# Kernel tuning notes

Hardware: AMD Instinct MI355X
Metric: run time of the kernel (lower is better)

## Reference

```python
"""Hybrid parallel-head-group backbone for a diffusion / flow-matching generator over latent tokens.

Each of DEPTH layers is a single adaLN-modulated pre-RMSNorm mixer sub-layer whose mixing width
(2 * D_MODEL) is split into two parallel head groups that read the same normalised input:
  * Fourier group (FNet): Re(2-D DFT over (positions, 64 channels)) per channel group, linear map, SiLU gate
  * SSD group (Mamba-2): centred depthwise conv on x/B/C, bidirectional chunked SSD scan (separate
    dt/A per direction), D skip, SiLU gate with grouped gated RMSNorm
Both come from ONE combined input projection and are concatenated into ONE output projection.
Context tokens are an un-noised prefix using the same weights, modulated by c_ctx; they read only
context; latent scans start from the final context scan state of the same direction.

Inputs:  x (BATCH, SEQ, D_MODEL), c (BATCH, D_MODEL), ctx (BATCH, CTX_LEN, D_MODEL), c_ctx (D_MODEL,)
         plus per-layer weights stacked along a leading DEPTH axis.
Output:  latent stream (BATCH, SEQ, D_MODEL) after the final RMSNorm.
"""
import jax, jax.numpy as jnp
from jax import lax
import numpy as np

D_MODEL = 1024
BATCH = 8
SEQ = 2048
DEPTH = 4

CTX_LEN = 256
GRID_W = 64
EXPAND = 2
D_INNER = EXPAND * D_MODEL
D_FOURIER = D_INNER // 4
FOURIER_GROUP = 64
N_FOURIER_GROUPS = D_FOURIER // FOURIER_GROUP
D_SSD = D_INNER - D_FOURIER
SSD_HEAD_DIM = 64
N_SSD_HEADS = D_SSD // SSD_HEAD_DIM
N_BC_GROUPS = 4
HEADS_PER_GROUP = N_SSD_HEADS // N_BC_GROUPS
D_STATE = 128
CONV_K = 3
CONV_CH = D_SSD + 2 * N_BC_GROUPS * D_STATE
CHUNK = 128
D_PROJ = 2 * D_FOURIER + D_SSD + CONV_CH + 2 * N_SSD_HEADS
PROJ_SPLITS = (D_FOURIER, 2 * D_FOURIER, 2 * D_FOURIER + D_SSD, 2 * D_FOURIER + D_SSD + CONV_CH)
EPS = 1e-6


def rmsnorm(x, w):
    xf = x.astype(jnp.float32)
    xf = xf * lax.rsqrt(jnp.mean(xf * xf, axis=-1, keepdims=True) + EPS)
    return xf.astype(x.dtype) * w


def segsum(a):
    cum = jnp.cumsum(a, axis=-1)
    diff = cum[..., :, None] - cum[..., None, :]
    t = a.shape[-1]
    mask = jnp.tril(jnp.ones((t, t), dtype=bool))
    return jnp.where(mask, diff, -jnp.inf)


def ssd_chunked(x, dt, A, B, C, h0):
    """Chunked SSD scan (Mamba-2 state-space duality) with initial state.
    x (b,l,g,r,p), dt (b,l,g,r), A (g,r) negative, B/C (b,l,g,n), h0 (b,g,r,p,n).
    Returns y (b,l,g,r,p) and final state (b,g,r,p,n)."""
    bsz, length, g, r, p = x.shape
    n = B.shape[-1]
    nc = length // CHUNK
    xc = (x * dt[..., None]).reshape(bsz, nc, CHUNK, g, r, p)
    bc = B.reshape(bsz, nc, CHUNK, g, n)
    cc = C.reshape(bsz, nc, CHUNK, g, n)
    a = (dt * A).reshape(bsz, nc, CHUNK, g, r).transpose(0, 3, 4, 1, 2)
    a_cum = jnp.cumsum(a, axis=-1)
    lmat = jnp.exp(segsum(a))
    cb = jnp.einsum('bclgn,bcsgn->bgcls', cc, bc)
    y_diag = jnp.einsum('bgcls,bgrcls,bcsgrp->bclgrp', cb, lmat, xc)
    decay_states = jnp.exp(a_cum[..., -1:] - a_cum)
    states = jnp.einsum('bcsgn,bgrcs,bcsgrp->bcgrpn', bc, decay_states, xc)
    states = jnp.concatenate([h0[:, None], states], axis=1)
    chunk_a = jnp.pad(a_cum[..., -1], ((0, 0), (0, 0), (0, 0), (1, 0)))
    decay_chunk = jnp.exp(segsum(chunk_a))
    new_states = jnp.einsum('bgrzc,bcgrpn->bzgrpn', decay_chunk, states)
    prev_states, h_final = new_states[:, :-1], new_states[:, -1]
    y_off = jnp.einsum('bclgn,bcgrpn,bgrcl->bclgrp', cc, prev_states, jnp.exp(a_cum))
    y = (y_diag + y_off).reshape(bsz, length, g, r, p)
    return y, h_final


def depthwise_conv_grid(u, w, bias, rows, cols):
    bsz, length, ch = u.shape
    img = u.reshape(bsz, rows, cols, ch)
    out = lax.conv_general_dilated(img, w[:, :, None, :], window_strides=(1, 1), padding='SAME',
                                   dimension_numbers=('NHWC', 'HWIO', 'NHWC'), feature_group_count=ch)
    return jax.nn.silu(out.reshape(bsz, length, ch) + bias)


def fourier_mixer(u, zf, w_f, b_f):
    bsz, length, _ = u.shape
    uf = u.astype(jnp.float32).reshape(bsz, length, N_FOURIER_GROUPS, FOURIER_GROUP)
    mixed = jnp.fft.fft2(uf, axes=(1, 3), norm='ortho').real.reshape(bsz, length, D_FOURIER)
    mixed = mixed.astype(u.dtype) @ w_f + b_f
    return mixed * jax.nn.silu(zf)


def ssd_mixer(xbc, dt_raw, zs, dt_bias, a_log, d_skip, norm_w, h0_f, h0_b):
    bsz, length, _ = xbc.shape
    f32 = jnp.float32
    g, r, p, n = N_BC_GROUPS, HEADS_PER_GROUP, SSD_HEAD_DIM, D_STATE
    xs, bm, cm = jnp.split(xbc.astype(f32), [D_SSD, D_SSD + g * n], axis=-1)
    xs = xs.reshape(bsz, length, g, r, p)
    bm = bm.reshape(bsz, length, g, n)
    cm = cm.reshape(bsz, length, g, n)
    dt = jax.nn.softplus(dt_raw.astype(f32).reshape(bsz, length, 2, N_SSD_HEADS) + dt_bias.astype(f32))
    A = -jnp.exp(a_log.astype(f32)).reshape(2, g, r)
    dt_f = dt[:, :, 0].reshape(bsz, length, g, r)
    dt_b = dt[:, :, 1].reshape(bsz, length, g, r)
    flip = lambda t: jnp.flip(t, axis=1)
    y_f, h_f = ssd_chunked(xs, dt_f, A[0], bm, cm, h0_f)
    y_b, h_b = ssd_chunked(flip(xs), flip(dt_b), A[1], flip(bm), flip(cm), h0_b)
    y = y_f + flip(y_b) + d_skip.astype(f32).reshape(g, r)[:, :, None] * xs
    gated = y.reshape(bsz, length, g, r * p) * jax.nn.silu(zs.astype(f32)).reshape(bsz, length, g, r * p)
    gated = gated * lax.rsqrt(jnp.mean(gated * gated, axis=-1, keepdims=True) + EPS)
    out = gated.reshape(bsz, length, D_SSD).astype(zs.dtype) * norm_w
    return out, h_f, h_b


def token_mixer(h, rows, cols, w_in, conv_w, conv_b, dt_bias, a_log, d_skip, ssd_norm_w,
                w_fourier, b_fourier, h0_f, h0_b):
    u, zf, zs, xbc, dt_raw = jnp.split(h @ w_in, PROJ_SPLITS, axis=-1)
    four = fourier_mixer(u, zf, w_fourier, b_fourier)
    xbc = depthwise_conv_grid(xbc, conv_w, conv_b, rows, cols)
    ssd, h_f, h_b = ssd_mixer(xbc, dt_raw, zs, dt_bias, a_log, d_skip, ssd_norm_w, h0_f, h0_b)
    return jnp.concatenate([four, ssd], axis=-1), h_f, h_b


def setup_inputs(seed: int = 0) -> dict:
    key = jax.random.key(seed)
    ks = jax.random.split(key, 20)
    f32 = jnp.float32
    nrm = lambda k, shape, s: jax.random.normal(k, shape, f32) * s
    dt0 = jnp.exp(jax.random.uniform(ks[9], (DEPTH, 2, N_SSD_HEADS), f32,
                                     minval=np.log(1e-3), maxval=np.log(1e-1)))
    return {
        "x": nrm(ks[0], (BATCH, SEQ, D_MODEL), 1.0),
        "c": nrm(ks[1], (BATCH, D_MODEL), 1.0),
        "ctx": nrm(ks[2], (BATCH, CTX_LEN, D_MODEL), 1.0),
        "c_ctx": nrm(ks[3], (D_MODEL,), 1.0),
        "norm_w": 1.0 + nrm(ks[4], (DEPTH, D_MODEL), 0.05),
        "w_ada": nrm(ks[5], (DEPTH, D_MODEL, 3 * D_MODEL), 0.5 * D_MODEL ** -0.5),
        "b_ada": nrm(ks[6], (DEPTH, 3 * D_MODEL), 0.02),
        "w_in": nrm(ks[7], (DEPTH, D_MODEL, D_PROJ), D_MODEL ** -0.5),
        "conv_w": nrm(ks[8], (DEPTH, CONV_K, CONV_K, CONV_CH), 1.0 / CONV_K),
        "conv_b": nrm(ks[10], (DEPTH, CONV_CH), 0.02),
        "dt_bias": dt0 + jnp.log(-jnp.expm1(-dt0)),
        "a_log": jnp.log(jax.random.uniform(ks[11], (DEPTH, 2, N_SSD_HEADS), f32, minval=1.0, maxval=16.0)),
        "d_skip": 1.0 + nrm(ks[12], (DEPTH, N_SSD_HEADS), 0.1),
        "ssd_norm_w": 1.0 + nrm(ks[13], (DEPTH, D_SSD), 0.05),
        "w_fourier": nrm(ks[14], (DEPTH, D_FOURIER, D_FOURIER), D_FOURIER ** -0.5),
        "b_fourier": nrm(ks[15], (DEPTH, D_FOURIER), 0.02),
        "w_out": nrm(ks[16], (DEPTH, D_INNER, D_MODEL), D_INNER ** -0.5),
        "final_norm_w": 1.0 + nrm(ks[17], (D_MODEL,), 0.05),
    }


def reference(x, c, ctx, c_ctx, norm_w, w_ada, b_ada, w_in, conv_w, conv_b, dt_bias, a_log, d_skip,
              ssd_norm_w, w_fourier, b_fourier, w_out, final_norm_w):
    bsz, seq_len, _ = x.shape
    ctx_len = ctx.shape[1]
    rows = seq_len // GRID_W
    zeros_state = jnp.zeros((bsz, N_BC_GROUPS, HEADS_PER_GROUP, SSD_HEAD_DIM, D_STATE), jnp.float32)
    silu_c = jax.nn.silu(c)
    silu_cc = jax.nn.silu(c_ctx)
    for i in range(DEPTH):
        mod = silu_c @ w_ada[i] + b_ada[i]
        shift, scale, gate = jnp.split(mod, 3, axis=-1)
        mod_c = silu_cc @ w_ada[i] + b_ada[i]
        shift_c, scale_c, gate_c = jnp.split(mod_c, 3, axis=-1)
        layer = (w_in[i], conv_w[i], conv_b[i], dt_bias[i], a_log[i], d_skip[i], ssd_norm_w[i],
                 w_fourier[i], b_fourier[i])
        hc = rmsnorm(ctx, norm_w[i]) * (1.0 + scale_c) + shift_c
        ctx_mix, h_f, h_b = token_mixer(hc, 1, ctx_len, *layer, zeros_state, zeros_state)
        hx = rmsnorm(x, norm_w[i]) * (1.0 + scale[:, None]) + shift[:, None]
        x_mix, _, _ = token_mixer(hx, rows, GRID_W, *layer, h_f, h_b)
        x = x + gate[:, None] * (x_mix @ w_out[i])
        if i < DEPTH - 1:
            ctx = ctx + gate_c * (ctx_mix @ w_out[i])
    return rmsnorm(x, final_norm_w)
```

## Files before the change

### kernel.hip

```cpp
#include <hip/hip_runtime.h>
#include <hip/hip_cooperative_groups.h>
#include <cstdio>
#include <cstdint>
namespace cg = cooperative_groups;

typedef unsigned short bf16_t;
typedef short bf16x8 __attribute__((ext_vector_type(8)));
typedef float f32x4 __attribute__((ext_vector_type(4)));
typedef unsigned u32x4 __attribute__((ext_vector_type(4)));
typedef unsigned u32x2 __attribute__((ext_vector_type(2)));

constexpr int DM = 1024, NB = 8, SEQ = 2048, DEPTH = 4, CTXL = 256, GRIDW = 64;
constexpr int DF = 512, DSSD = 1536, NH = 24, NG = 4, HPG = 6, DSTATE = 128, HD = 64;
constexpr int CONVCH = 2560, DPROJ = 5168;
constexpr int MLAT = NB * SEQ, MCTX = NB * CTXL, MTOT = MLAT + MCTX;
constexpr int PJ = 4608;
constexpr int PJ_ZF = 0, PJ_ZS = 512, PJ_XS = 2048, PJ_B = 3584, PJ_C = 4096;
constexpr int N1 = 4864;
constexpr int NDT = 48;
constexpr float EPS = 1e-6f;
constexpr int NT = 512;
constexpr int LDS_BYTES = 147456 + 1024;

constexpr size_t al256(size_t x) { return (x + 255) & ~(size_t)255; }
constexpr size_t WS_CTL  = 0;
constexpr size_t WS_MOD  = 65536;
constexpr size_t WS_XC   = al256(WS_MOD + (size_t)DEPTH * 9 * 3072 * 4);
constexpr size_t WS_H    = al256(WS_XC + (size_t)MCTX * DM * 4);
constexpr size_t WS_STASH= al256(WS_H + (size_t)MTOT * DM * 2);
constexpr size_t WS_PROJ = al256(WS_STASH + (size_t)MTOT * DSSD * 2);
constexpr size_t WS_UT   = al256(WS_PROJ + (size_t)MTOT * PJ * 2);
constexpr size_t WS_DT   = al256(WS_UT + (size_t)MTOT * 512 * 2);
constexpr size_t WS_W1   = al256(WS_DT + (size_t)MTOT * NDT * 4);
constexpr size_t WS_WU   = al256(WS_W1 + (size_t)N1 * DM * 2);
constexpr size_t WS_WO   = al256(WS_WU + (size_t)512 * DM * 2);
constexpr size_t WS_WF   = al256(WS_WO + (size_t)DM * 2048 * 2);
constexpr size_t WS_DFT  = al256(WS_WF + (size_t)2 * 512 * 1024 * 2);
constexpr size_t WS_DFTC = al256(WS_DFT + (size_t)2048 * 2048 * 2);
constexpr size_t WS_RSQ  = al256(WS_DFTC + (size_t)256 * 256 * 2);
constexpr size_t WS_END  = al256(WS_RSQ + (size_t)MTOT * 4 * 4);
static_assert(WS_END <= (size_t)338690048, "workspace map exceeds 4 x the largest tensor");

struct Params {
    const float *x, *c, *ctx, *c_ctx, *norm_w, *w_ada, *b_ada, *w_in, *conv_w, *conv_b, *dt_bias, *a_log, *d_skip, *ssd_norm_w, *w_fourier, *b_fourier, *w_out, *final_norm_w;
    float* out; unsigned char* ws;
    int ph_lo, ph_hi;
    int wv;
    int fuse_final;
};

typedef __bf16 bf16v2_t __attribute__((ext_vector_type(2)));
typedef float f32x2_t __attribute__((ext_vector_type(2)));
__device__ __forceinline__ unsigned pk2(float lo, float hi) { return __builtin_bit_cast(unsigned, __builtin_convertvector((f32x2_t){lo, hi}, bf16v2_t)); }
__device__ __forceinline__ unsigned f2bf(float f) { return pk2(f, 0.f) & 0xffffu; }
__device__ __forceinline__ float bf2f(unsigned h) { return __builtin_bit_cast(float, h << 16); }
__device__ __forceinline__ float bf2f_hi(unsigned w) { return __builtin_bit_cast(float, w & 0xffff0000u); }
extern "C" __device__ float fmul1(float, float) __asm("llvm.amdgcn.fmul.legacy");
__device__ __forceinline__ float fadd1(float a, float b) { float r; asm("v_add_f32_e32 %0, %1, %2" : "=v"(r) : "v"(a), "v"(b)); return r; }
__device__ __forceinline__ float silu_f(float v) { return v * __builtin_amdgcn_rcpf(1.f + __expf(-v)); }
__device__ __forceinline__ float softplus_f(float v) { return v > 15.f ? v : __logf(1.f + __expf(v)); }
__device__ __forceinline__ int opaque_i(int x) { asm volatile("" : "+v"(x)); return x; }
__device__ __forceinline__ int lane_id() { int l; asm volatile("v_mbcnt_lo_u32_b32 %0, -1, 0\n\tv_mbcnt_hi_u32_b32 %0, -1, %0" : "=v"(l)); return l; }
__device__ __forceinline__ float shx(float v, int o, int lane) { return __int_as_float(__builtin_amdgcn_ds_bpermute((lane ^ o) << 2, __float_as_int(v))); }
__device__ __forceinline__ float shup(float v, int o, int lane) { return __int_as_float(__builtin_amdgcn_ds_bpermute((lane - o) << 2, __float_as_int(v))); }
__device__ __forceinline__ float rdl(float v, int l) { return __int_as_float(__builtin_amdgcn_readlane(__float_as_int(v), l)); }
#define ST16_WT(p_, v_) asm volatile("global_store_dwordx4 %0, %1, off sc1\n\ts_nop 1" :: "v"(p_), "v"(v_) : "memory")
#define ST8_WT(p_, v_)  asm volatile("global_store_dwordx2 %0, %1, off sc1\n\ts_nop 1" :: "v"(p_), "v"(v_) : "memory")
#define TIDX_W(wv_) opaque_i(((wv_) << 6) | lane_id())
#define TIDX TIDX_W(p.wv)
__device__ __forceinline__ float wave_sum(float v, int lane) {
#pragma unroll
    for (int o = 1; o < 64; o <<= 1) v += shx(v, o, lane);
    return v;
}

__device__ __forceinline__ void ph_mod(const Params& p, unsigned char* smem, int bid, int G) {
    float (*s)[DM] = (float (*)[DM])smem;
    float* red = (float*)(smem + 9 * DM * 4);
    const int tid = TIDX, jj = tid & 63, kq = tid >> 6;
    const int nitems = DEPTH * (3072 / 64);
    if (bid >= nitems) return;
    { float cv[18];
#pragma unroll
      for (int q = 0; q < 18; ++q) { const int e = tid + NT * q, r = e / DM, k = e % DM; cv[q] = r < 8 ? p.c[r * DM + k] : p.c_ctx[k]; }
#pragma unroll
      for (int q = 0; q < 18; ++q) { const int e = tid + NT * q; s[e / DM][e % DM] = silu_f(cv[q]); } }
    __syncthreads();
    float* mod = (float*)(p.ws + WS_MOD);
    const int lane = tid & 63, kk = lane >> 4, c4 = lane & 15;
    for (int it = bid; it < nitems; it += G) {
        const int i = it / 48;
        f32x4 acc4[9];
#pragma unroll
        for (int r = 0; r < 9; ++r) acc4[r] = (f32x4){0.f, 0.f, 0.f, 0.f};
        const int kb = kq * 128 + 32 * kk;
        const float* w = p.w_ada + ((size_t)i * DM + kb) * 3072 + (it % 48) * 64 + 4 * c4;
        for (int t0 = 0; t0 < 32; t0 += 8) {
            f32x4 wv[8];
#pragma unroll
            for (int t = 0; t < 8; ++t) wv[t] = *(const f32x4*)(w + (size_t)(t0 + t) * 3072);
#pragma unroll
            for (int r = 0; r < 9; ++r) { const f32x4 sa = *(const f32x4*)&s[r][kb + t0], sb = *(const f32x4*)&s[r][kb + t0 + 4];
                acc4[r] += wv[0] * sa.x + wv[1] * sa.y + wv[2] * sa.z + wv[3] * sa.w + wv[4] * sb.x + wv[5] * sb.y + wv[6] * sb.z + wv[7] * sb.w; } }
#pragma unroll
        for (int o = 16; o < 64; o <<= 1)
#pragma unroll
            for (int r = 0; r < 9; ++r) { acc4[r].x += shx(acc4[r].x, o, lane); acc4[r].y += shx(acc4[r].y, o, lane); acc4[r].z += shx(acc4[r].z, o, lane); acc4[r].w += shx(acc4[r].w, o, lane); }
        if (kk == 0) {
#pragma unroll
            for (int r = 0; r < 9; ++r) *(f32x4*)&red[(kq * 9 + r) * 64 + 4 * c4] = acc4[r]; }

        __syncthreads();
        for (int e = tid; e < 9 * 64; e += NT) { const int r = e / 64, c = e % 64; float v = 0.f;
#pragma unroll
            for (int q = 0; q < 8; ++q) v += red[(q * 9 + r) * 64 + c];
            const int jc = (it % 48) * 64 + c; mod[((size_t)i * 9 + r) * 3072 + jc] = v + p.b_ada[i * 3072 + jc]; }
        __syncthreads();
    }
}

__device__ __forceinline__ void ph_dftgen(const Params& p, int bid, int G) {
    bf16_t* D = (bf16_t*)(p.ws + WS_DFT); bf16_t* Dc = (bf16_t*)(p.ws + WS_DFTC);
    const size_t n1 = (size_t)2048 * 2048 / 2, n2 = (size_t)256 * 256 / 2;
    for (size_t e = (size_t)bid * NT + TIDX; e < n1 + n2; e += (size_t)G * NT) {
        if (e < n1) { const int row = (int)(e / 1024), l = (int)(e % 1024) * 2; const int k = (row & 1023) + 1;
            const float a0 = 2.f * ((k * l) & 2047) / 2048.f, a1 = 2.f * ((k * (l + 1)) & 2047) / 2048.f;
            ((unsigned*)D)[e] = row >= 1024 ? pk2(sinpif(a0), sinpif(a1)) : pk2(cospif(a0), cospif(a1)); }
        else { const size_t e2 = e - n1; const int row = (int)(e2 / 128), l = (int)(e2 % 128) * 2; const int k = (row & 127) + 1;
            const float a0 = 2.f * ((k * l) & 255) / 256.f, a1 = 2.f * ((k * (l + 1)) & 255) / 256.f;
            ((unsigned*)Dc)[e2] = row >= 128 ? pk2(sinpif(a0), sinpif(a1)) : pk2(cospif(a0), cospif(a1)); }
    }
}
__device__ __forceinline__ void ph_dft_row0(const Params& p, int cw, int ncw) {
    const int lane = TIDX & 63; const bf16_t* ut = (const bf16_t*)(p.ws + WS_UT); bf16_t* pq = (bf16_t*)(p.ws + WS_H);
    for (int it = cw * 4; it < NB * 512; it += ncw * 4) {
        u32x4 v[4][4];
#pragma unroll
        for (int u = 0; u < 4; ++u)
#pragma unroll
            for (int q = 0; q < 4; ++q) v[u][q] = *(const u32x4*)(ut + (size_t)(it + u) * SEQ + (lane + 64 * q) * 8);
        float a[4];
#pragma unroll
        for (int u = 0; u < 4; ++u) { float t = 0.f;
#pragma unroll
            for (int q = 0; q < 4; ++q) { const u32x4 w = v[u][q]; t += bf2f(w.x & 0xffffu) + bf2f_hi(w.x) + bf2f(w.y & 0xffffu) + bf2f_hi(w.y) + bf2f(w.z & 0xffffu) + bf2f_hi(w.z) + bf2f(w.w & 0xffffu) + bf2f_hi(w.w); }
            a[u] = t; }
#pragma unroll
        for (int o = 1; o < 64; o <<= 1) {
#pragma unroll
            for (int u = 0; u < 4; ++u) a[u] += shx(a[u], o, lane); }
        if (lane < 4) { const int n = it + lane; const float av = (lane == 0 ? a[0] : lane == 1 ? a[1] : lane == 2 ? a[2] : a[3]) * 0.00276213586f;
            bf16_t* q = pq + (size_t)((n >> 9) * SEQ) * 1024 + (n & 511); q[0] = (bf16_t)f2bf(av); q[512] = 0; }
    }
    for (int it = cw * 4; it < NB * 512; it += ncw * 4) {
        u32x2 v[4];
#pragma unroll
        for (int u = 0; u < 4; ++u) v[u] = *(const u32x2*)(ut + (size_t)NB * 512 * SEQ + (size_t)(it + u) * CTXL + lane * 4);
        float a[4];
#pragma unroll
        for (int u = 0; u < 4; ++u) a[u] = bf2f(v[u].x & 0xffffu) + bf2f_hi(v[u].x) + bf2f(v[u].y & 0xffffu) + bf2f_hi(v[u].y);
#pragma unroll
        for (int o = 1; o < 64; o <<= 1) {
#pragma unroll
            for (int u = 0; u < 4; ++u) a[u] += shx(a[u], o, lane); }
        if (lane < 4) { const int n = it + lane; const float av = (lane == 0 ? a[0] : lane == 1 ? a[1] : lane == 2 ? a[2] : a[3]) * 0.0078125f;
            bf16_t* q = pq + (size_t)(MLAT + (n >> 9) * CTXL) * 1024 + (n & 511); q[0] = (bf16_t)f2bf(av); q[512] = 0; }
    }
}

__device__ __forceinline__ void transpose_wide(const float* src, int ldn, int c0, int nvalid, bf16_t* dst, int K, int tk, int tn, unsigned char* smem, int wv) {
    __attribute__((address_space(3))) float* t = (__attribute__((address_space(3))) float*)((__attribute__((address_space(3))) unsigned char*)smem + 20480);
    const int tid = TIDX_W(wv);
    float v[32];
#pragma unroll
    for (int q = 0; q < 32; ++q) { const int e = tid + NT * q, kk = e >> 8, nn = e & 255, n = tn * 256 + nn; v[q] = (n < nvalid) ? src[(size_t)(tk * 64 + kk) * ldn + c0 + n] : 0.f; }
#pragma unroll
    for (int q = 0; q < 32; ++q) { const int e = tid + NT * q; t[(e >> 8) * 257 + (e & 255)] = v[q]; }
    __syncthreads();
#pragma unroll
    for (int q = 0; q < 4; ++q) { const int e = tid + NT * q, nn = e & 255, c = e >> 8;
        const __attribute__((address_space(3))) float* s = t + (8 * c) * 257 + nn;
        u32x4 o; o.x = pk2(s[0], s[257]); o.y = pk2(s[2 * 257], s[3 * 257]); o.z = pk2(s[4 * 257], s[5 * 257]); o.w = pk2(s[6 * 257], s[7 * 257]);
        *(u32x4*)(dst + (size_t)(tn * 256 + nn) * K + tk * 64 + 8 * c) = o; }
    __syncthreads();
}
__device__ __forceinline__ void ph_convert(const Params& p, unsigned char* smem, int layer, int parts, int bid, int G) {
    float (*t)[65] = (float (*)[65])smem;
    float* cs = (float*)(smem + 64 * 65 * 4); float* sn = cs + 64;
    const float* w_in = p.w_in + (size_t)layer * DM * DPROJ;
    const float* w_out = p.w_out + (size_t)layer * 2048 * DM;
    const float* w_f = p.w_fourier + (size_t)layer * 512 * 512;
    bf16_t* W1 = (bf16_t*)(p.ws + WS_W1); bf16_t* WU = (bf16_t*)(p.ws + WS_WU); bf16_t* WO = (bf16_t*)(p.ws + WS_WO); bf16_t* WF = (bf16_t*)(p.ws + WS_WF) + (size_t)(layer & 1) * 512 * 1024;
    if (bid < 0) return;
    if (TIDX < 64) { cs[TIDX] = cospif(2.f * TIDX / 64.f); sn[TIDX] = sinpif(2.f * TIDX / 64.f); }
    __syncthreads();
    constexpr int T1 = (DM / 64) * (N1 / 256), TO = (2048 / 64) * (DM / 256), TU = (DM / 64) * (512 / 256), TFp = 8 * 8;
    for (int it = bid; it < T1 + TO + TU + TFp; it += G) {
        int r = it;
        { const int cls = r < T1 ? 0 : r < T1 + TO ? 1 : r < T1 + TO + TU ? 0 : 2; if (!((parts >> cls) & 1)) continue; }
        if (r < T1) { transpose_wide(w_in, DPROJ, 512, PJ + NDT, W1, DM, r / (N1 / 256), r % (N1 / 256), smem, p.wv); continue; } r -= T1;
        if (r < TO) { transpose_wide(w_out, DM, 0, DM, WO, 2048, r / (DM / 256), r % (DM / 256), smem, p.wv); continue; } r -= TO;
        if (r < TU) { transpose_wide(w_in, DPROJ, 0, 512, WU, DM, r / 2, r % 2, smem, p.wv); continue; } r -= TU;
        { const int g = r / 8, nb = r % 8, tid = TIDX;
          { float tv[8];
#pragma unroll
            for (int q = 0; q < 8; ++q) { const int e = tid + NT * q; tv[q] = w_f[(size_t)(g * 64 + e / 64) * 512 + nb * 64 + e % 64]; }
#pragma unroll
            for (int q = 0; q < 8; ++q) { const int e = tid + NT * q; t[e / 64][e % 64] = tv[q]; } }
          __syncthreads();
          for (int e = tid; e < 64 * 64; e += NT) { const int m = e % 64, nn = e / 64;
              float ac = 0.f, as = 0.f; int idx = 0;
#pragma unroll 8
              for (int cc = 0; cc < 64; ++cc) { const float tv = t[cc][nn]; ac += tv * cs[idx]; as -= tv * sn[idx]; idx = (idx + m) & 63; }
              bf16_t* wq = WF + (size_t)(nb * 64 + nn) * 1024 + g * 64 + m; wq[0] = (bf16_t)f2bf(ac); wq[512] = (bf16_t)f2bf(as); }
          __syncthreads(); }
    }
}

__device__ __forceinline__ void ph_norm(const Params& p, int layer, int bid, int G) {
    const int tid = TIDX, lane = tid & 63; const int gw = bid * 8 + (tid >> 6), NGW = G * 8;
    const float* mod = (const float*)(p.ws + WS_MOD) + (size_t)layer * 9 * 3072;
    const float* nw = p.norm_w + layer * DM;
    bf16_t* H = (bf16_t*)(p.ws + WS_H);
    constexpr int RB = 3;
    for (int r0 = gw * RB; r0 < MTOT; r0 += NGW * RB) {
        const float* src[RB]; int rr[RB]; f32x4 v[RB][4]; float ss[RB];
#pragma unroll
        for (int u = 0; u < RB; ++u) { const int row = r0 + u;
            if (row < MLAT) { src[u] = (layer == 0 ? p.x : p.out) + (size_t)row * DM; rr[u] = row / SEQ; }
            else { src[u] = (layer == 0 ? p.ctx : (const float*)(p.ws + WS_XC)) + (size_t)(row - MLAT) * DM; rr[u] = 8; } }
#pragma unroll
        for (int u = 0; u < RB; ++u)
#pragma unroll
            for (int j = 0; j < 4; ++j) v[u][j] = *(const f32x4*)(src[u] + j * 256 + lane * 4);
#pragma unroll
        for (int u = 0; u < RB; ++u) { float a = 0.f;
#pragma unroll
            for (int j = 0; j < 4; ++j) a += v[u][j].x * v[u][j].x + v[u][j].y * v[u][j].y + v[u][j].z * v[u][j].z + v[u][j].w * v[u][j].w;
            ss[u] = a; }
#pragma unroll
        for (int o = 1; o < 64; o <<= 1) {
#pragma unroll
            for (int u = 0; u < RB; ++u) ss[u] += shx(ss[u], o, lane); }
#pragma unroll
        for (int u = 0; u < RB; ++u) { const float rinv = rsqrtf(ss[u] * (1.f / DM) + EPS); const float* sh = mod + rr[u] * 3072; const float* sc = sh + 1024;
#pragma unroll
            for (int j = 0; j < 4; ++j) { const int c = j * 256 + lane * 4;
                const f32x4 w = *(const f32x4*)(nw + c), s1 = *(const f32x4*)(sc + c), s0 = *(const f32x4*)(sh + c);
                const float o0 = v[u][j].x * rinv * w.x * (1.f + s1.x) + s0.x, o1 = v[u][j].y * rinv * w.y * (1.f + s1.y) + s0.y;
                const float o2 = v[u][j].z * rinv * w.z * (1.f + s1.z) + s0.z, o3 = v[u][j].w * rinv * w.w * (1.f + s1.w) + s0.w;
                u32x2 o; o.x = pk2(o0, o1); o.y = pk2(o2, o3);
                *(u32x2*)(H + (size_t)(r0 + u) * DM + c) = o; } }
    }
}

constexpr int CW_PANEL = 8320;
namespace pg8 {
#define PG8_LAS __attribute__((address_space(3)))
constexpr int BM = 256, BK = 64, HALF = 128, HTB = HALF * BK * 2  , STAGE_BYTES = 8 * HTB, NXCD = 8, WGM = 8;
constexpr int EPI_LDS = STAGE_BYTES, EPI_WAVE = 2048;
__host__ __device__ __forceinline__ int lds_byte(int r, int c) { const int st = (r >> 4) * 2 + (c >> 5), rr = r & 15, cc = c & 31, ob = rr * 64 + cc * 2; return st * 1024 + (ob ^ (((ob >> 9) & 1) << 5)); }
__host__ __device__ __forceinline__ void stage_rc(int b, int& R, int& C) { const int st = b / 1024, sb = b % 1024, swz = sb ^ (((sb >> 9) & 1) << 5); R = (st >> 1) * 16 + swz / 64; C = (st & 1) * 32 + (swz % 64) / 2; }
__host__ __device__ __forceinline__ int perm32(int rho) { const int n = rho >> 4, i = rho & 15; return 8 * (i >> 2) + 4 * n + (i & 3); }

struct Unit { int pm, pn; };
struct Gemm { const bf16_t* A; const bf16_t* Bt; int lda, ldb, K; };

struct StaticOrder {
    int nM, nN, nwg, G, c, pm0;
    __host__ __device__ void init(int M, int N, int G_, int c_, int pm0_ = 0) { nM = M / BM; nN = N / BM; nwg = nM * nN; G = G_; c = c_; pm0 = pm0_; }
    __host__ __device__ bool next(int i, Unit& u) const {
        const long L = (long)i * G + c; if (L >= nwg) return false;
        int wgid = (int)L; { const int q = nwg / NXCD, r = nwg % NXCD, xcd = wgid % NXCD, off = wgid / NXCD; wgid = (xcd < r ? xcd * (q + 1) : r * (q + 1) + (xcd - r) * q) + off; }
        const int nig = WGM * nN, gid = wgid / nig, fm = gid * WGM, gsz = (nM - fm) < WGM ? (nM - fm) : WGM;
        u.pm = pm0 + fm + ((wgid % nig) % gsz); u.pn = (wgid % nig) / gsz; return true;
    }
};
__device__ __forceinline__ unsigned cvt_pk_bf16(float lo, float hi) { unsigned r; asm volatile("v_cvt_pk_bf16_f32 %0, %1, %2" : "=v"(r) : "v"(lo), "v"(hi)); return r; }

template <class Epi>
__device__ __forceinline__ void gemm_phase(PG8_LAS unsigned char* lds, const Gemm g, const StaticOrder& S, const Epi& E, int wv) {
    const int tid = TIDX_W(wv), wid = __builtin_amdgcn_readfirstlane(tid >> 6), lane = tid & 63, wr = wid >> 2, wc = wid & 3, fr = lane & 15, fq = lane >> 4;
    const int K = g.K, nt = K / BK;
    unsigned voffA[2], voffB[2];
#pragma unroll
    for (int i = 0; i < 2; ++i) { int R, C; stage_rc(tid * 16 + i * 8192, R, C); const int Rb = Epi::PERM ? ((R >> 5) * 64 + perm32(R & 31)) : R;
        voffA[i] = (unsigned)(R * g.lda + C) * 2u; voffB[i] = (unsigned)(Rb * g.ldb + C) * 2u; }
    const size_t kstep = (size_t)(BK * 2);
    const size_t hstepA = (size_t)HALF * g.lda * 2, hstepB = (size_t)(Epi::PERM ? 32 : HALF) * g.ldb * 2;
    const size_t tstepA = 2 * hstepA, tstepB = (size_t)BM * g.ldb * 2;
    const unsigned ldsw = (unsigned)wid * 1024u;
    const int aoff = lds_byte(wr * 64 + fr, fq * 8), boff = lds_byte(wc * 32 + fr, fq * 8);
#define PG8_SA(b, h) (((b) * 2 + (h)) * HTB)
#define PG8_SB(b, h) ((4 + (b) * 2 + (h)) * HTB)
#define PG8_STAGE(bufoff, gbase, voff) do { _Pragma("unroll") for (int _i = 0; _i < 2; ++_i) \
        __builtin_amdgcn_global_load_lds((const unsigned*)((const char*)(gbase) + (voff)[_i]), (PG8_LAS unsigned*)(lds + (bufoff) + ldsw + _i * 8192), 16, 0, 0); } while (0)
#define PG8_LDA(dst, b, h) do { _Pragma("unroll") for (int m = 0; m < 4; ++m) _Pragma("unroll") for (int k = 0; k < 2; ++k) dst[m][k] = *(const PG8_LAS bf16x8*)(lds + PG8_SA(b, h) + aoff + m * 2048 + k * 1024); } while (0)
#define PG8_LDB(dst, b, h) do { _Pragma("unroll") for (int n = 0; n < 2; ++n) _Pragma("unroll") for (int k = 0; k < 2; ++k) dst[n][k] = *(const PG8_LAS bf16x8*)(lds + PG8_SB(b, h) + boff + n * 2048 + k * 1024); } while (0)
#define PG8_MMA(ai, bj, At, Bt) do { __builtin_amdgcn_s_setprio(1); _Pragma("unroll") for (int m = 0; m < 4; ++m) _Pragma("unroll") for (int n = 0; n < 2; ++n) _Pragma("unroll") for (int k = 0; k < 2; ++k) \
        acc[ai][bj][m][n] = __builtin_amdgcn_mfma_f32_16x16x32_bf16(Bt[n][k], At[m][k], acc[ai][bj][m][n], 0, 0, 0); __builtin_amdgcn_s_setprio(0); } while (0)
#define PG8_WAIT_V(n) asm volatile("s_waitcnt vmcnt(" #n ")" ::: "memory")
#define PG8_WAIT_L(n) asm volatile("s_waitcnt lgkmcnt(" #n ")" ::: "memory")
#define PG8_BAR __builtin_amdgcn_s_barrier()
#define PG8_SCHED __builtin_amdgcn_sched_barrier(0)
    Unit cur, nxt; int ui = 0;
    if (!S.next(0, cur)) return;
    f32x4 acc[2][2][4][2];
#pragma unroll
    for (int a = 0; a < 2; ++a)
#pragma unroll
        for (int b = 0; b < 2; ++b)
#pragma unroll
            for (int m = 0; m < 4; ++m)
#pragma unroll
                for (int n = 0; n < 2; ++n) acc[a][b][m][n] = (f32x4){0.f, 0.f, 0.f, 0.f};
    bf16x8 At[4][2], B0[2][2], B1[2][2];
    const char* cA = (const char*)g.A + (size_t)cur.pm * tstepA; const char* cB = (const char*)g.Bt + (size_t)cur.pn * tstepB;
    PG8_STAGE(PG8_SB(0, 0), cB, voffB); PG8_STAGE(PG8_SB(0, 1), cB + hstepB, voffB); PG8_STAGE(PG8_SA(0, 0), cA, voffA); PG8_STAGE(PG8_SA(0, 1), cA + hstepA, voffA);
    if (wr == 1) PG8_BAR;
    PG8_WAIT_V(2); PG8_BAR;
    PG8_STAGE(PG8_SB(1, 0), cB + kstep, voffB); PG8_STAGE(PG8_SA(1, 0), cA + kstep, voffA); PG8_STAGE(PG8_SB(1, 1), cB + hstepB + kstep, voffB);
    PG8_WAIT_V(6); PG8_BAR;
    for (;;) {
        const bool has_next = S.next(ui + 1, nxt);
        const char* nA = has_next ? (const char*)g.A + (size_t)nxt.pm * tstepA : cA; const char* nB = has_next ? (const char*)g.Bt + (size_t)nxt.pn * tstepB : cB;
        for (int t = 0; t < nt; t += 2) {
            const bool last = (t == nt - 2);
            const char* a1 = cA + (size_t)(t + 1) * kstep;
            const char* a2 = last ? nA : cA + (size_t)(t + 2) * kstep; const char* b2 = last ? nB : cB + (size_t)(t + 2) * kstep;
            const char* a3 = a2 + kstep; const char* b3 = b2 + kstep;
            PG8_LDB(B0, 0, 0); PG8_LDB(B1, 0, 1); PG8_SCHED; PG8_LDA(At, 0, 0); PG8_STAGE(PG8_SA(1, 1), a1 + hstepA, voffA);
            PG8_WAIT_V(8); PG8_WAIT_L(0); PG8_BAR; PG8_MMA(0, 0, At, B0); PG8_MMA(0, 1, At, B1); PG8_BAR; PG8_SCHED;
            PG8_LDA(At, 0, 1); PG8_STAGE(PG8_SB(0, 0), b2, voffB); PG8_STAGE(PG8_SB(0, 1), b2 + hstepB, voffB); PG8_STAGE(PG8_SA(0, 0), a2, voffA);
            PG8_WAIT_V(8); PG8_WAIT_L(0); PG8_BAR; PG8_MMA(1, 0, At, B0); PG8_MMA(1, 1, At, B1); PG8_BAR; PG8_SCHED;
            PG8_LDB(B0, 1, 0); PG8_LDB(B1, 1, 1); PG8_SCHED; PG8_LDA(At, 1, 0); PG8_STAGE(PG8_SA(0, 1), a2 + hstepA, voffA);
            PG8_WAIT_V(8); PG8_WAIT_L(0); PG8_BAR; PG8_MMA(0, 0, At, B0); PG8_MMA(0, 1, At, B1); PG8_BAR; PG8_SCHED;
            PG8_LDA(At, 1, 1); PG8_STAGE(PG8_SB(1, 0), b3, voffB); PG8_STAGE(PG8_SB(1, 1), b3 + hstepB, voffB); PG8_STAGE(PG8_SA(1, 0), a3, voffA);
            PG8_WAIT_V(8); PG8_WAIT_L(0); PG8_BAR; PG8_MMA(1, 0, At, B0); PG8_MMA(1, 1, At, B1); PG8_BAR; PG8_SCHED;
        }
        if (wr == 0) PG8_BAR;
        E(acc, cur, wr, wc, lane_id(), lds + EPI_LDS + wid * EPI_WAVE);
        if (!has_next) break;
#pragma unroll
        for (int a = 0; a < 2; ++a)
#pragma unroll
            for (int b = 0; b < 2; ++b)
#pragma unroll
                for (int m = 0; m < 4; ++m)
#pragma unroll
                    for (int n = 0; n < 2; ++n) acc[a][b][m][n] = (f32x4){0.f, 0.f, 0.f, 0.f};
        cur = nxt; cA = nA; cB = nB; ++ui;
        if (wr == 1) PG8_BAR;
    }
    PG8_WAIT_V(0);
    PG8_BAR;
#undef PG8_SA
#undef PG8_SB
#undef PG8_STAGE
#undef PG8_LDA
#undef PG8_LDB
#undef PG8_MMA
#undef PG8_WAIT_V
#undef PG8_WAIT_L
#undef PG8_BAR
#undef PG8_SCHED
}
typedef f32x4 AccT[2][2][4][2];
__device__ __forceinline__ void xp32_w(PG8_LAS unsigned char* xl, int fr, int c, const f32x4& v) { *(PG8_LAS f32x4*)(xl + fr * 128 + (((c ^ fr) & 7) << 4)) = v; }
__device__ __forceinline__ f32x4 xp32_r(const PG8_LAS unsigned char* xl, int r, int c) { return *(const PG8_LAS f32x4*)(xl + r * 128 + (((c ^ r) & 7) << 4)); }
__device__ __forceinline__ void xpw(PG8_LAS unsigned char* xl, int lane, const u32x4& w0, const u32x4& w1, u32x4& o0, u32x4& o1) {
    const int fr = lane & 15, fq = lane >> 4, t8 = lane >> 3, c8 = lane & 7;
    *(PG8_LAS u32x4*)(xl + fr * 128 + (((fq ^ fr) & 7) << 4)) = w0; *(PG8_LAS u32x4*)(xl + fr * 128 + ((((4 + fq) ^ fr) & 7) << 4)) = w1;
    const PG8_LAS unsigned char* rp = xl + t8 * 128 + (((c8 ^ t8) & 7) << 4);
    o0 = *(const PG8_LAS u32x4*)rp; o1 = *(const PG8_LAS u32x4*)(rp + 1024);
}
__device__ __forceinline__ void xpw_rev(PG8_LAS unsigned char* xl, int lane, const u32x4& w0, const u32x4& w1, u32x4& o0, u32x4& o1) {
    const int fr = lane & 15, fq = lane >> 4, t8 = lane >> 3, c8 = lane & 7;
    PG8_LAS unsigned char* wp = xl + t8 * 128 + (((c8 ^ t8) & 7) << 4);
    *(PG8_LAS u32x4*)wp = w0; *(PG8_LAS u32x4*)(wp + 1024) = w1;
    o0 = *(const PG8_LAS u32x4*)(xl + fr * 128 + (((fq ^ fr) & 7) << 4)); o1 = *(const PG8_LAS u32x4*)(xl + fr * 128 + ((((4 + fq) ^ fr) & 7) << 4));
}
__device__ __forceinline__ u32x4 pack8(const f32x4& v0, const f32x4& v1) { u32x4 w; w.x = cvt_pk_bf16(v0[0], v0[1]); w.y = cvt_pk_bf16(v0[2], v0[3]); w.z = cvt_pk_bf16(v1[0], v1[1]); w.w = cvt_pk_bf16(v1[2], v1[3]); return w; }

struct EpiProj { static constexpr bool PERM = true; bf16_t* proj; float* dt;
    __device__ __forceinline__ void operator()(const AccT& acc, const Unit& u, int wr, int wc, int lane, PG8_LAS unsigned char* xl) const {
        if (u.pn * BM >= PJ) {
            const int fr = lane & 15, fq = lane >> 4, row0 = u.pm * BM + wr * 64 + fr;
            if (wc == 0) {
#pragma unroll
                for (int ai = 0; ai < 2; ++ai)
#pragma unroll
                    for (int m = 0; m < 4; ++m) { float* q = dt + (size_t)(row0 + ai * HALF + m * 16) * NDT + 8 * fq; *(f32x4*)q = acc[ai][0][m][0]; *(f32x4*)(q + 4) = acc[ai][0][m][1];
                        if (fq < 2) { *(f32x4*)(q + 32) = acc[ai][1][m][0]; *(f32x4*)(q + 36) = acc[ai][1][m][1]; } }
            }
            return;
        }
        const int t8 = lane >> 3, c8 = lane & 7;
        bf16_t* q0 = proj + (size_t)(u.pm * BM + wr * 64 + t8) * PJ + u.pn * BM + wc * 64 + 8 * c8;
#pragma unroll
        for (int ai = 0; ai < 2; ++ai)
#pragma unroll
            for (int m = 0; m < 4; ++m) { u32x4 o0, o1;
                xpw(xl, lane, pack8(acc[ai][0][m][0], acc[ai][0][m][1]), pack8(acc[ai][1][m][0], acc[ai][1][m][1]), o0, o1);
                bf16_t* q = q0 + (size_t)(ai * HALF + 16 * m) * PJ;
                { bf16_t* q1 = q + (size_t)8 * PJ;
                  ST16_WT(q, o0); ST16_WT(q1, o1); } }
    } };
struct EpiUt { static constexpr bool PERM = true; bf16_t* ut;
    __device__ __forceinline__ void operator()(const AccT& acc, const Unit& u, int wr, int wc, int lane, PG8_LAS unsigned char* xl) const {
        const int t8 = lane >> 3, c8 = lane & 7;
        const int gc0 = u.pm * BM + wr * 64 + t8, tok = u.pn * BM + wc * 64 + 8 * c8;
        bf16_t* qb; int ld;
        if (tok < MLAT) { const int b = tok / SEQ, l = tok % SEQ; qb = ut + (size_t)b * 512 * SEQ + l; ld = SEQ; }
        else { const int t = tok - MLAT, b = t / CTXL, l = t % CTXL; qb = ut + (size_t)NB * 512 * SEQ + (size_t)b * 512 * CTXL + l; ld = CTXL; }
#pragma unroll
        for (int ai = 0; ai < 2; ++ai)
#pragma unroll
            for (int m = 0; m < 4; ++m) { u32x4 o0, o1;
                xpw(xl, lane, pack8(acc[ai][0][m][0], acc[ai][0][m][1]), pack8(acc[ai][1][m][0], acc[ai][1][m][1]), o0, o1);
                const int gc = gc0 + ai * HALF + 16 * m;
                *(u32x4*)(qb + (size_t)gc * ld) = o0; *(u32x4*)(qb + (size_t)(gc + 8) * ld) = o1; }
    } };
struct EpiPQ { static constexpr bool PERM = true; bf16_t* pq; int rowbase, L; float scale;
    __device__ __forceinline__ void operator()(const AccT& acc, const Unit& u, int wr, int wc, int lane, PG8_LAS unsigned char* xl) const {
        const int t8 = lane >> 3, c8 = lane & 7;
        const int row0 = u.pm * BM + wr * 64 + t8, n = u.pn * BM + wc * 64 + 8 * c8, Lh = L >> 1;
        bf16_t* qn = pq + (size_t)(rowbase + (n >> 9) * L) * 1024 + (n & 511);
#pragma unroll
        for (int ai = 0; ai < 2; ++ai)
#pragma unroll
            for (int m = 0; m < 4; ++m) { u32x4 o[2];
                xpw(xl, lane, pack8(acc[ai][0][m][0] * scale, acc[ai][0][m][1] * scale), pack8(acc[ai][1][m][0] * scale, acc[ai][1][m][1] * scale), o[0], o[1]);
#pragma unroll
                for (int s_ = 0; s_ < 2; ++s_) { const int r = row0 + ai * HALF + 16 * m + 8 * s_, part = r >= Lh ? 1 : 0, k = r - part * Lh + 1;
                    bf16_t* q = qn + part * 512;
                    *(u32x4*)(q + (size_t)k * 1024) = o[s_];
                    if (k < Lh) { const unsigned sm = part ? 0x80008000u : 0u; u32x4 w = o[s_]; w.x ^= sm; w.y ^= sm; w.z ^= sm; w.w ^= sm;
                        *(u32x4*)(q + (size_t)(L - k) * 1024) = w; } } }
    } };
struct EpiFl { static constexpr bool PERM = true; bf16_t* proj; const float* bias;
    __device__ __forceinline__ void operator()(const AccT& acc, const Unit& u, int wr, int wc, int lane, PG8_LAS unsigned char* xl) const {
        const int fq = lane >> 4, t8 = lane >> 3, c8 = lane & 7;
        f32x4 bv[2][2];
#pragma unroll
        for (int bj = 0; bj < 2; ++bj)
#pragma unroll
            for (int n = 0; n < 2; ++n) bv[bj][n] = *(const f32x4*)(bias + u.pn * BM + wc * 64 + bj * 32 + 8 * fq + 4 * n);
        bf16_t* q0 = proj + (size_t)(u.pm * BM + wr * 64 + t8) * PJ + PJ_ZF + u.pn * BM + wc * 64 + 8 * c8;
#pragma unroll
        for (int ai = 0; ai < 2; ++ai) {
            u32x4 z[4][2];
#pragma unroll
            for (int m = 0; m < 4; ++m)
#pragma unroll
                for (int s_ = 0; s_ < 2; ++s_) z[m][s_] = *(const u32x4*)(q0 + (size_t)(ai * HALF + m * 16 + 8 * s_) * PJ);
#pragma unroll
            for (int m = 0; m < 4; ++m) { u32x4 zf[2], w[2], o0, o1;
                xpw_rev(xl, lane, z[m][0], z[m][1], zf[0], zf[1]);
#pragma unroll
                for (int bj = 0; bj < 2; ++bj) { const f32x4 v0 = acc[ai][bj][m][0] + bv[bj][0], v1 = acc[ai][bj][m][1] + bv[bj][1]; const u32x4 zz = zf[bj];
                    w[bj].x = cvt_pk_bf16(v0[0] * silu_f(bf2f(zz.x & 0xffffu)), v0[1] * silu_f(bf2f_hi(zz.x))); w[bj].y = cvt_pk_bf16(v0[2] * silu_f(bf2f(zz.y & 0xffffu)), v0[3] * silu_f(bf2f_hi(zz.y)));
                    w[bj].z = cvt_pk_bf16(v1[0] * silu_f(bf2f(zz.z & 0xffffu)), v1[1] * silu_f(bf2f_hi(zz.z))); w[bj].w = cvt_pk_bf16(v1[2] * silu_f(bf2f(zz.w & 0xffffu)), v1[3] * silu_f(bf2f_hi(zz.w))); }
                xpw(xl, lane, w[0], w[1], o0, o1);
                bf16_t* q = q0 + (size_t)(ai * HALF + m * 16) * PJ;
                *(u32x4*)q = o0; *(u32x4*)(q + (size_t)8 * PJ) = o1; }
            asm volatile("" ::: "memory"); }
    } };
struct EpiOut { static constexpr bool PERM = false; const float* xsrc; float* xdst; const float* csrc; float* cdst; const float* mod;
    __device__ __forceinline__ void operator()(const AccT& acc, const Unit& u, int wr, int wc, int lane, PG8_LAS unsigned char* xl) const {
        const int fr = lane & 15, fq = lane >> 4, t8 = lane >> 3, c8 = lane & 7;
        const int row0 = u.pm * BM + wr * 64 + t8, col0 = u.pn * BM + wc * 32 + 4 * c8;
        const bool lat = u.pm < MLAT / BM;
        const float* gp = mod + (lat ? (u.pm >> 3) : 8) * 3072 + 2048 + col0;
        const float* src = lat ? xsrc : csrc - (size_t)MLAT * DM; float* dst = lat ? xdst : cdst - (size_t)MLAT * DM;
        f32x4 gv[2];
#pragma unroll
        for (int bj = 0; bj < 2; ++bj) gv[bj] = *(const f32x4*)(gp + bj * HALF);
#pragma unroll
        for (int ai = 0; ai < 2; ++ai)
#pragma unroll
            for (int mp = 0; mp < 2; ++mp) {
                f32x4 bs[2][2][2];
#pragma unroll
                for (int mm = 0; mm < 2; ++mm)
#pragma unroll
                    for (int bj = 0; bj < 2; ++bj)
#pragma unroll
                        for (int s_ = 0; s_ < 2; ++s_) bs[mm][bj][s_] = *(const f32x4*)(src + (size_t)(row0 + ai * HALF + (2 * mp + mm) * 16 + 8 * s_) * DM + col0 + bj * HALF);
#pragma unroll
                for (int mm = 0; mm < 2; ++mm)
#pragma unroll
                    for (int bj = 0; bj < 2; ++bj) { const int m = 2 * mp + mm;
                        xp32_w(xl, fr, fq, acc[ai][bj][m][0]); xp32_w(xl, fr, 4 + fq, acc[ai][bj][m][1]);
#pragma unroll
                        for (int s_ = 0; s_ < 2; ++s_) { const size_t off = (size_t)(row0 + ai * HALF + m * 16 + 8 * s_) * DM + col0 + bj * HALF;
                            *(f32x4*)(dst + off) = bs[mm][bj][s_] + gv[bj] * xp32_r(xl, 8 * s_ + t8, c8); } }
                asm volatile("" ::: "memory"); }
    } };
struct EpiOutNorm { static constexpr bool PERM = false; const float* xsrc; float* xdst; const float* csrc; float* cdst; const float* mod; const float* nw; const float* nmod; bf16_t* Hn; float* rsq; unsigned* cnt; unsigned target;
    __device__ __forceinline__ void operator()(const AccT& acc, const Unit& u, int wr, int wc, int lane_, PG8_LAS unsigned char* xl) const {
        const int lane = opaque_i(lane_);
        const int fr = lane & 15, fq = lane >> 4, t8 = lane >> 3, c8 = lane & 7, wid = wr * 4 + wc, tid = wid * 64 + lane;
        const int row0 = u.pm * BM + wr * 64 + t8, col0 = u.pn * BM + wc * 32 + 4 * c8;
        PG8_LAS unsigned char* sh = xl - wid * EPI_WAVE;
        const bool lat = u.pm < MLAT / BM; const int mrow = lat ? (u.pm >> 3) : 8;
        const float* gp = mod + mrow * 3072 + 2048 + col0;
        const float* src = lat ? xsrc : csrc - (size_t)MLAT * DM; float* dst = lat ? xdst : cdst - (size_t)MLAT * DM;
        f32x4 gv[2];
#pragma unroll
        for (int bj = 0; bj < 2; ++bj) gv[bj] = *(const f32x4*)(gp + bj * HALF);
        f32x4 xn[2][4][2][2];
        float ssq[2][4][2];
#pragma unroll
        for (int ai = 0; ai < 2; ++ai)
#pragma unroll
            for (int mp = 0; mp < 2; ++mp) {
                f32x4 bs[2][2][2];
#pragma unroll
                for (int mm = 0; mm < 2; ++mm)
#pragma unroll
                    for (int bj = 0; bj < 2; ++bj)
#pragma unroll
                        for (int s_ = 0; s_ < 2; ++s_) bs[mm][bj][s_] = *(const f32x4*)(src + (size_t)(row0 + ai * HALF + (2 * mp + mm) * 16 + 8 * s_) * DM + col0 + bj * HALF);
#pragma unroll
                for (int mm = 0; mm < 2; ++mm) { const int m = 2 * mp + mm;
#pragma unroll
                    for (int bj = 0; bj < 2; ++bj) {
                        xp32_w(xl, fr, fq, acc[ai][bj][m][0]); xp32_w(xl, fr, 4 + fq, acc[ai][bj][m][1]);
#pragma unroll
                        for (int s_ = 0; s_ < 2; ++s_) xn[ai][m][bj][s_] = bs[mm][bj][s_] + gv[bj] * xp32_r(xl, 8 * s_ + t8, c8); }
#pragma unroll
                    for (int s_ = 0; s_ < 2; ++s_) { const f32x4 a = xn[ai][m][0][s_], b = xn[ai][m][1][s_];
                        ssq[ai][m][s_] = a.x * a.x + a.y * a.y + a.z * a.z + a.w * a.w + b.x * b.x + b.y * b.y + b.z * b.z + b.w * b.w; } }
                asm volatile("" ::: "memory"); }
#pragma unroll
        for (int o = 1; o < 8; o <<= 1)
#pragma unroll
            for (int ai = 0; ai < 2; ++ai)
#pragma unroll
                for (int m = 0; m < 4; ++m)
#pragma unroll
                    for (int s_ = 0; s_ < 2; ++s_) ssq[ai][m][s_] += __int_as_float(__builtin_amdgcn_ds_bpermute((lane ^ o) << 2, __float_as_int(ssq[ai][m][s_])));
        asm volatile("s_waitcnt lgkmcnt(0)" ::: "memory"); __builtin_amdgcn_s_barrier();
        if (c8 == 0) {
#pragma unroll
            for (int ai = 0; ai < 2; ++ai)
#pragma unroll
                for (int m = 0; m < 4; ++m)
#pragma unroll
                    for (int s_ = 0; s_ < 2; ++s_) *(PG8_LAS float*)(sh + (wc * 256 + wr * 64 + ai * HALF + m * 16 + 8 * s_ + t8) * 4) = ssq[ai][m][s_]; }
        asm volatile("s_waitcnt lgkmcnt(0)" ::: "memory"); __builtin_amdgcn_s_barrier();
        if (tid < 256) { const float t = *(PG8_LAS float*)(sh + tid * 4) + *(PG8_LAS float*)(sh + (256 + tid) * 4) + *(PG8_LAS float*)(sh + (512 + tid) * 4) + *(PG8_LAS float*)(sh + (768 + tid) * 4);
            __hip_atomic_store(rsq + (size_t)(u.pm * BM + tid) * 4 + u.pn, t, __ATOMIC_RELAXED, __HIP_MEMORY_SCOPE_AGENT); }
        asm volatile("s_waitcnt vmcnt(0)" ::: "memory"); __builtin_amdgcn_s_barrier();
        if (tid == 0) {
            (void)__hip_atomic_fetch_add(cnt + 64 * u.pm, 1u, __ATOMIC_RELAXED, __HIP_MEMORY_SCOPE_AGENT);
            unsigned sp = 0; while (__hip_atomic_load(cnt + 64 * u.pm, __ATOMIC_RELAXED, __HIP_MEMORY_SCOPE_AGENT) < target) { __builtin_amdgcn_s_sleep(2); if (++sp > (1u << 21)) break; } }
        __builtin_amdgcn_s_barrier(); asm volatile("" ::: "memory");
        if (tid < 256) { const float* rp = rsq + (size_t)(u.pm * BM + tid) * 4;
            const float q0 = __hip_atomic_load(rp, __ATOMIC_RELAXED, __HIP_MEMORY_SCOPE_AGENT), q1 = __hip_atomic_load(rp + 1, __ATOMIC_RELAXED, __HIP_MEMORY_SCOPE_AGENT),
                        q2 = __hip_atomic_load(rp + 2, __ATOMIC_RELAXED, __HIP_MEMORY_SCOPE_AGENT), q3 = __hip_atomic_load(rp + 3, __ATOMIC_RELAXED, __HIP_MEMORY_SCOPE_AGENT);
            *(PG8_LAS float*)(sh + 4096 + tid * 4) = rsqrtf(((q0 + q1) + (q2 + q3)) * (1.f / DM) + EPS); }
        asm volatile("s_waitcnt lgkmcnt(0)" ::: "memory"); __builtin_amdgcn_s_barrier();
#pragma unroll
        for (int ai = 0; ai < 2; ++ai)
#pragma unroll
            for (int m = 0; m < 4; ++m)
#pragma unroll
                for (int s_ = 0; s_ < 2; ++s_)
#pragma unroll
                    for (int bj = 0; bj < 2; ++bj) *(f32x4*)(dst + (size_t)(row0 + ai * HALF + m * 16 + 8 * s_) * DM + col0 + bj * HALF) = xn[ai][m][bj][s_];
        const float* sh_ = nmod + mrow * 3072 + col0;
        f32x4 gw[2], s0[2];
#pragma unroll
        for (int bj = 0; bj < 2; ++bj) { const f32x4 w = *(const f32x4*)(nw + col0 + bj * HALF), s1 = *(const f32x4*)(sh_ + 1024 + bj * HALF);
            gw[bj] = (f32x4){w.x * (1.f + s1.x), w.y * (1.f + s1.y), w.z * (1.f + s1.z), w.w * (1.f + s1.w)}; s0[bj] = *(const f32x4*)(sh_ + bj * HALF); }
#pragma unroll
        for (int ai = 0; ai < 2; ++ai)
#pragma unroll
            for (int m = 0; m < 4; ++m)
#pragma unroll
                for (int s_ = 0; s_ < 2; ++s_) { const int rl = wr * 64 + ai * HALF + m * 16 + 8 * s_ + t8; const float ri = *(PG8_LAS float*)(sh + 4096 + rl * 4);
#pragma unroll
                    for (int bj = 0; bj < 2; ++bj) { const f32x4 v = xn[ai][m][bj][s_];
                        u32x2 o; o.x = cvt_pk_bf16(v.x * ri * gw[bj].x + s0[bj].x, v.y * ri * gw[bj].y + s0[bj].y); o.y = cvt_pk_bf16(v.z * ri * gw[bj].z + s0[bj].z, v.w * ri * gw[bj].w + s0[bj].w);
                        *(u32x2*)(Hn + (size_t)(u.pm * BM + rl) * DM + col0 + bj * HALF) = o; } }
    } };
struct EpiOutFin { static constexpr bool PERM = false; const float* xsrc; float* out; const float* mod; const float* fw; float* rsq; unsigned* cnt; unsigned target;
    __device__ __forceinline__ void operator()(const AccT& acc, const Unit& u, int wr, int wc, int lane_, PG8_LAS unsigned char* xl) const {
        const int lane = opaque_i(lane_);
        const int fr = lane & 15, fq = lane >> 4, t8 = lane >> 3, c8 = lane & 7, wid = wr * 4 + wc, tid = wid * 64 + lane;
        const int row0 = u.pm * BM + wr * 64 + t8, col0 = u.pn * BM + wc * 32 + 4 * c8;
        PG8_LAS unsigned char* sh = xl - wid * EPI_WAVE;
        const float* gp = mod + (u.pm >> 3) * 3072 + 2048 + col0;
        f32x4 gv[2];
#pragma unroll
        for (int bj = 0; bj < 2; ++bj) gv[bj] = *(const f32x4*)(gp + bj * HALF);
        f32x4 xn[2][4][2][2];
        float ssq[2][4][2];
#pragma unroll
        for (int ai = 0; ai < 2; ++ai)
#pragma unroll
            for (int mp = 0; mp < 2; ++mp) {
                f32x4 bs[2][2][2];
#pragma unroll
                for (int mm = 0; mm < 2; ++mm)
#pragma unroll
                    for (int bj = 0; bj < 2; ++bj)
#pragma unroll
                        for (int s_ = 0; s_ < 2; ++s_) bs[mm][bj][s_] = *(const f32x4*)(xsrc + (size_t)(row0 + ai * HALF + (2 * mp + mm) * 16 + 8 * s_) * DM + col0 + bj * HALF);
#pragma unroll
                for (int mm = 0; mm < 2; ++mm) { const int m = 2 * mp + mm;
#pragma unroll
                    for (int bj = 0; bj < 2; ++bj) {
                        xp32_w(xl, fr, fq, acc[ai][bj][m][0]); xp32_w(xl, fr, 4 + fq, acc[ai][bj][m][1]);
#pragma unroll
                        for (int s_ = 0; s_ < 2; ++s_) xn[ai][m][bj][s_] = bs[mm][bj][s_] + gv[bj] * xp32_r(xl, 8 * s_ + t8, c8); }
#pragma unroll
                    for (int s_ = 0; s_ < 2; ++s_) { const f32x4 a = xn[ai][m][0][s_], b = xn[ai][m][1][s_];
                        ssq[ai][m][s_] = a.x * a.x + a.y * a.y + a.z * a.z + a.w * a.w + b.x * b.x + b.y * b.y + b.z * b.z + b.w * b.w; } }
                asm volatile("" ::: "memory"); }
#pragma unroll
        for (int o = 1; o < 8; o <<= 1)
#pragma unroll
            for (int ai = 0; ai < 2; ++ai)
#pragma unroll
                for (int m = 0; m < 4; ++m)
#pragma unroll
                    for (int s_ = 0; s_ < 2; ++s_) ssq[ai][m][s_] += __int_as_float(__builtin_amdgcn_ds_bpermute((lane ^ o) << 2, __float_as_int(ssq[ai][m][s_])));
        asm volatile("s_waitcnt lgkmcnt(0)" ::: "memory"); __builtin_amdgcn_s_barrier();
        if (c8 == 0) {
#pragma unroll
            for (int ai = 0; ai < 2; ++ai)
#pragma unroll
                for (int m = 0; m < 4; ++m)
#pragma unroll
                    for (int s_ = 0; s_ < 2; ++s_) *(PG8_LAS float*)(sh + (wc * 256 + wr * 64 + ai * HALF + m * 16 + 8 * s_ + t8) * 4) = ssq[ai][m][s_]; }
        asm volatile("s_waitcnt lgkmcnt(0)" ::: "memory"); __builtin_amdgcn_s_barrier();
        if (tid < 256) { const float t = *(PG8_LAS float*)(sh + tid * 4) + *(PG8_LAS float*)(sh + (256 + tid) * 4) + *(PG8_LAS float*)(sh + (512 + tid) * 4) + *(PG8_LAS float*)(sh + (768 + tid) * 4);
            __hip_atomic_store(rsq + (size_t)(u.pm * BM + tid) * 4 + u.pn, t, __ATOMIC_RELAXED, __HIP_MEMORY_SCOPE_AGENT); }
        asm volatile("s_waitcnt vmcnt(0)" ::: "memory"); __builtin_amdgcn_s_barrier();
        if (tid == 0) {
            (void)__hip_atomic_fetch_add(cnt + 64 * u.pm, 1u, __ATOMIC_RELAXED, __HIP_MEMORY_SCOPE_AGENT);
            unsigned sp = 0; while (__hip_atomic_load(cnt + 64 * u.pm, __ATOMIC_RELAXED, __HIP_MEMORY_SCOPE_AGENT) < target) { __builtin_amdgcn_s_sleep(2); if (++sp > (1u << 21)) break; } }
        __builtin_amdgcn_s_barrier(); asm volatile("" ::: "memory");
        if (tid < 256) { const float* rp = rsq + (size_t)(u.pm * BM + tid) * 4;
            const float q0 = __hip_atomic_load(rp, __ATOMIC_RELAXED, __HIP_MEMORY_SCOPE_AGENT), q1 = __hip_atomic_load(rp + 1, __ATOMIC_RELAXED, __HIP_MEMORY_SCOPE_AGENT),
                        q2 = __hip_atomic_load(rp + 2, __ATOMIC_RELAXED, __HIP_MEMORY_SCOPE_AGENT), q3 = __hip_atomic_load(rp + 3, __ATOMIC_RELAXED, __HIP_MEMORY_SCOPE_AGENT);
            *(PG8_LAS float*)(sh + 4096 + tid * 4) = rsqrtf(((q0 + q1) + (q2 + q3)) * (1.f / DM) + EPS); }
        asm volatile("s_waitcnt lgkmcnt(0)" ::: "memory"); __builtin_amdgcn_s_barrier();
        f32x4 wv[2];
#pragma unroll
        for (int bj = 0; bj < 2; ++bj) wv[bj] = *(const f32x4*)(fw + col0 + bj * HALF);
#pragma unroll
        for (int ai = 0; ai < 2; ++ai)
#pragma unroll
            for (int m = 0; m < 4; ++m)
#pragma unroll
                for (int s_ = 0; s_ < 2; ++s_) { const int rl = wr * 64 + ai * HALF + m * 16 + 8 * s_ + t8; const float ri = *(PG8_LAS float*)(sh + 4096 + rl * 4);
#pragma unroll
                    for (int bj = 0; bj < 2; ++bj) { const f32x4 v = xn[ai][m][bj][s_];
                        *(f32x4*)(out + (size_t)(u.pm * BM + rl) * DM + col0 + bj * HALF) = (f32x4){v.x * ri * wv[bj].x, v.y * ri * wv[bj].y, v.z * ri * wv[bj].z, v.w * ri * wv[bj].w}; } }
    } };
}
template <class Epi>
__device__ __forceinline__ int fgemm_all_(int wv, unsigned char* smem, const bf16_t* A, int lda, const bf16_t* Bt, int ldb, int M, int N, int K, const Epi& epi, int first, int bid, int G, int row0 = 0) {
    if (bid < 0) return (M / 256) * (N / 256);
    pg8::StaticOrder S; S.init(M, N, G, (bid - first % G + G) % G, row0 / 256);
    pg8::gemm_phase<Epi>((PG8_LAS unsigned char*)smem, pg8::Gemm{A, Bt, lda, ldb, K}, S, epi, wv);
    return S.nwg;
}

__device__ __forceinline__ void ph_conv(const Params& p, unsigned char* smem, int layer, int it0, int it1, int bid, int G) {
    bf16_t* proj = (bf16_t*)(p.ws + WS_PROJ);
    const float* cw = p.conv_w + (size_t)layer * 9 * CONVCH; const float* cb = p.conv_b + (size_t)layer * CONVCH;
    const int tid = TIDX;
    constexpr int NCB = CONVCH / 32;
    if (bid < 0) return;
    const int cq = tid & 7, tl = tid >> 3;
    u32x4 pre[16];
#define CONV_CBLK(r_) ({ const int r__ = (r_), c__ = 8 * (r__ >> 4) + (r__ & 7); 2 * c__ + ((r__ >> 3) & 1); })
#define CONV_ISSUE(it_) do { const bf16_t* b_ = proj + (size_t)((it_) / NCB * SEQ) * PJ + PJ_XS + CONV_CBLK((it_) % NCB) * 32; \
        _Pragma("unroll") for (int q = 0; q < 16; ++q) { const int e = tid + NT * q; pre[q] = *(const u32x4*)(b_ + (size_t)(e >> 2) * PJ + (e & 3) * 8); } } while (0)
    const int lat_end = it1 < 8 * NCB ? it1 : 8 * NCB;
    constexpr int CW = GRIDW + 2, CH_ = SEQ / GRIDW + 2;
    if (it0 + bid < lat_end) {
        for (int s = tid; s < CH_ * CW; s += NT) { const int rr = s / CW, cc = s % CW;
            if (rr == 0 || rr == CH_ - 1 || cc == 0 || cc == CW - 1) { const unsigned z_ = (unsigned)opaque_i(0); const u32x4 zv = (u32x4){z_, z_, z_, z_};
                *(u32x4*)(smem + s * 64) = zv; *(u32x4*)(smem + s * 64 + 16) = zv; *(u32x4*)(smem + s * 64 + 32) = zv; *(u32x4*)(smem + s * 64 + 48) = zv; } }
    }
    int it = it0 + bid;
    if (it < lat_end) CONV_ISSUE(it);
    for (; it < it1; it += G) {
        const int sq = it / NCB, cblk = CONV_CBLK(it % NCB);
        int L, rows, cols, row0;
        if (sq < 8) { L = SEQ; rows = SEQ / GRIDW; cols = GRIDW; row0 = sq * SEQ; } else { L = CTXL; rows = 1; cols = CTXL; row0 = MLAT + (sq - 8) * CTXL; }
        bf16_t* base = proj + (size_t)row0 * PJ + PJ_XS + cblk * 32;
        if (sq < 8) {
#pragma unroll
            for (int q = 0; q < 16; ++q) { const int e = tid + NT * q, t = e >> 2; *(u32x4*)(smem + (((t >> 6) + 1) * CW + 1 + (t & 63)) * 64 + (e & 3) * 16) = pre[q]; }
        } else {
            for (int e = tid; e < L * 4; e += NT) { const int t = e >> 2, q = e & 3; *(u32x4*)(smem + t * 64 + q * 16) = *(const u32x4*)(base + (size_t)t * PJ + q * 8); }
        }
        __syncthreads();
        if (it + G < lat_end) CONV_ISSUE(it + G);
        const int ch = cblk * 32 + cq * 4;
        float w[9][4], bias[4];
#pragma unroll
        for (int k = 0; k < 9; ++k)
#pragma unroll
            for (int j = 0; j < 4; ++j) w[k][j] = cw[k * CONVCH + ch + j];
#pragma unroll
        for (int j = 0; j < 4; ++j) bias[j] = cb[ch + j];
        if (sq < 8) {
            const int c = tl;
            const unsigned char* colp = smem + (size_t)c * 64 + cq * 8;
            float W0[3][4], W1[3][4], W2[3][4];
#define CONV_LD(dst_, R_) do { const unsigned char* rp_ = colp + (size_t)(R_) * (CW * 64); const u32x2 v0_ = *(const u32x2*)rp_, v1_ = *(const u32x2*)(rp_ + 64), v2_ = *(const u32x2*)(rp_ + 128); \
                dst_[0][0] = bf2f(v0_.x & 0xffffu); dst_[0][1] = bf2f_hi(v0_.x); dst_[0][2] = bf2f(v0_.y & 0xffffu); dst_[0][3] = bf2f_hi(v0_.y); \
                dst_[1][0] = bf2f(v1_.x & 0xffffu); dst_[1][1] = bf2f_hi(v1_.x); dst_[1][2] = bf2f(v1_.y & 0xffffu); dst_[1][3] = bf2f_hi(v1_.y); \
                dst_[2][0] = bf2f(v2_.x & 0xffffu); dst_[2][1] = bf2f_hi(v2_.x); dst_[2][2] = bf2f(v2_.y & 0xffffu); dst_[2][3] = bf2f_hi(v2_.y); } while (0)
#define CONV_STEP(r_, T_, M_, B_) do { CONV_LD(B_, (r_) + 2); float a_[4] = {bias[0], bias[1], bias[2], bias[3]}; \
                _Pragma("unroll") for (int j = 0; j < 3; ++j) _Pragma("unroll") for (int e = 0; e < 4; ++e) a_[e] += w[j][e] * T_[j][e] + w[3 + j][e] * M_[j][e] + w[6 + j][e] * B_[j][e]; \
                u32x2 o_; o_.x = pk2(silu_f(a_[0]), silu_f(a_[1])); o_.y = pk2(silu_f(a_[2]), silu_f(a_[3])); \
                *(u32x2*)(base + (size_t)((r_) * GRIDW + c) * PJ + cq * 4) = o_; } while (0)
            CONV_LD(W0, 0); CONV_LD(W1, 1);
            for (int r = 0; r < SEQ / GRIDW; r += 3) {
                CONV_STEP(r, W0, W1, W2);
                if (r + 1 < SEQ / GRIDW) CONV_STEP(r + 1, W1, W2, W0);
                if (r + 2 < SEQ / GRIDW) CONV_STEP(r + 2, W2, W0, W1);
            }
#undef CONV_LD
#undef CONV_STEP
        } else {
            for (int t = tl; t < CTXL; t += 64) {
                float a[4] = {bias[0], bias[1], bias[2], bias[3]};
#pragma unroll
                for (int j = 0; j < 3; ++j) { const int c2 = t + j - 1; if (c2 < 0 || c2 >= CTXL) continue;
                    const u32x2 v = *(const u32x2*)(smem + c2 * 64 + cq * 8);
                    a[0] += w[3 + j][0] * bf2f(v.x & 0xffffu); a[1] += w[3 + j][1] * bf2f_hi(v.x); a[2] += w[3 + j][2] * bf2f(v.y & 0xffffu); a[3] += w[3 + j][3] * bf2f_hi(v.y); }
                u32x2 o; o.x = pk2(silu_f(a[0]), silu_f(a[1])); o.y = pk2(silu_f(a[2]), silu_f(a[3]));
                *(u32x2*)(base + (size_t)t * PJ + cq * 4) = o;
            }
        }
        __syncthreads();
    }
#undef CONV_ISSUE
#undef CONV_CBLK
}

constexpr int CW_IDLE = 8192, CW_CTXDONE = 8256;
__device__ __forceinline__ void cnt_signal(unsigned* cnt, int wv) {
    asm volatile("s_waitcnt vmcnt(0)" ::: "memory");
    __syncthreads();
    if (wv == 0 && lane_id() == 0) { __builtin_amdgcn_fence(__ATOMIC_RELEASE, "agent"); asm volatile("s_waitcnt vmcnt(0)" ::: "memory"); (void)__hip_atomic_fetch_add(cnt, 1u, __ATOMIC_RELAXED, __HIP_MEMORY_SCOPE_AGENT); }
}
__device__ __forceinline__ void cnt_signal_wt(unsigned* cnt, int wv) {
    asm volatile("s_waitcnt vmcnt(0)" ::: "memory");
    __syncthreads();
    if (wv == 0 && lane_id() == 0) (void)__hip_atomic_fetch_add(cnt, 1u, __ATOMIC_RELAXED, __HIP_MEMORY_SCOPE_AGENT);
}
__device__ __forceinline__ void cnt_wait(unsigned* cnt, unsigned target, int wv) {
    if (wv == 0 && lane_id() == 0) {
        unsigned sp = 0; while (__hip_atomic_load(cnt, __ATOMIC_RELAXED, __HIP_MEMORY_SCOPE_AGENT) < target) { __builtin_amdgcn_s_sleep(2); if (++sp > (1u << 21)) break; }
    }
    __syncthreads();
    __builtin_amdgcn_fence(__ATOMIC_ACQUIRE, "agent"); asm volatile("s_waitcnt vmcnt(0)" ::: "memory");
}

namespace ssd {
#define LAS __attribute__((address_space(3)))
typedef float f32x16 __attribute__((ext_vector_type(16)));
typedef float f32x8 __attribute__((ext_vector_type(8)));
typedef short s16x4 __attribute__((ext_vector_type(4)));
typedef __bf16 bf16v8 __attribute__((ext_vector_type(8)));
constexpr int OFF_BH = 0, OFF_XH = 16384, OFF_SIMG = 32768, OFF_TAB = 49152, TABSZ = 3072, OFF_YST = 49152 + 2 * TABSZ, TEAM_BYTES = OFF_YST + 16384;
constexpr int T_ACUM = 0, T_DT = 512, T_RF = 1024, T_W = 1536, T_EAC = 2048, T_E = 2560;
constexpr int NCHUNK = (CTXL + SEQ) / 128;
__device__ __forceinline__ unsigned off_b(unsigned row, unsigned ch) { return 256u * row + 16u * (ch ^ (((row & 3) << 2) | ((row >> 2) & 3))); }
__device__ __forceinline__ int crow(int r, int h) { return (r & 3) + 8 * (r >> 2) + 4 * h; }
#define MFMA32(a, b, c) __builtin_amdgcn_mfma_f32_32x32x16_bf16((a), (b), (c), 0, 0, 0)
__device__ __forceinline__ LAS unsigned char* las_ptr(unsigned a) { return (LAS unsigned char*)(size_t)a; }
__device__ __forceinline__ unsigned las_int(LAS unsigned char* p) { return (unsigned)(size_t)p; }
__device__ __forceinline__ bf16x8 trpair(LAS unsigned char* p0, LAS unsigned char* p1) {
    const s16x4 lo = __builtin_amdgcn_ds_read_tr16_b64_v4i16((LAS s16x4*)p0), hi = __builtin_amdgcn_ds_read_tr16_b64_v4i16((LAS s16x4*)p1);
    return __builtin_shufflevector(lo, hi, 0, 1, 2, 3, 4, 5, 6, 7);
}

__device__ __forceinline__ void ph_ssd(const Params& p, unsigned char* smem_, int layer, int bid, int G) {
    const int tid = TIDX, lane0 = tid & 63, wave = __builtin_amdgcn_readfirstlane(tid >> 6), d = wave >> 2, wi = wave & 3;
    const int i = d ? 3 - wi : wi, nb = wi;
    int lane = lane0, tt = tid & 255, h = lane >> 5, l31 = lane & 31;
    LAS unsigned char* lb = (LAS unsigned char*)smem_ + d * TEAM_BYTES;
    LAS unsigned char* BH = lb + OFF_BH; LAS unsigned char* XH = lb + OFF_XH; LAS unsigned char* SIMG = lb + OFF_SIMG;
    LAS unsigned char* YST = lb + OFF_YST;
    const bool tabwave = (i == 0);
    bf16_t* proj = (bf16_t*)(p.ws + WS_PROJ); const float* dtb = (const float*)(p.ws + WS_DT); bf16_t* stash = (bf16_t*)(p.ws + WS_STASH);
    unsigned tq = (lane & 15) >> 2, tp = lane & 3, tblk = (lane >> 4) & 1;
    for (int it = bid; it < NB * NH; it += G) {
        const int b = it % NB, head = it / NB, g = head / HPG;
        const float Aneg = -__expf(p.a_log[(layer * 2 + d) * NH + head]), dbias = p.dt_bias[(layer * 2 + d) * NH + head];
        const float dskip = d ? 0.f : p.d_skip[layer * NH + head];
        f32x16 st[2];
#pragma unroll
        for (int r = 0; r < 16; ++r) { st[0][r] = 0.f; st[1][r] = 0.f; }
#pragma unroll
        for (int q = 0; q < 4; ++q) { const unsigned z_ = (unsigned)opaque_i(0); *(LAS u32x4*)(SIMG + (tt + 256 * q) * 16) = (u32x4){z_, z_, z_, z_}; }
#define SSD_BASE(k_) ({ const int c_ = d ? ((k_) < 2 ? 1 - (k_) : NCHUNK + 1 - (k_)) : (k_); c_ < 2 ? MLAT + b * CTXL + 128 * c_ : b * SEQ + 128 * (c_ - 2); })
#define SSD_ROW(base_, t_) ((base_) + (d ? 127 - (t_) : (t_)))
#define SSD_TL(t_) ((unsigned)(d ? 127 - (t_) : (t_)))
#define SSD_PB(base_) ((const char*)proj + (size_t)(base_) * (PJ * 2))
#define SSD_SB(base_) ((char*)stash + (size_t)(base_) * (DSSD * 2))
#define SSD_LD_B(base_, half_, br_) do { _Pragma("unroll") for (int q = 0; q < 4; ++q) { const int t_ = 64 * (half_) + (tt >> 4) + 16 * q; \
            br_[q] = *(const u32x4*)(SSD_PB(base_) + (__umul24(SSD_TL(t_), (unsigned)(PJ * 2)) + (unsigned)((PJ_B + g * DSTATE + (tt & 15) * 8) * 2))); } } while (0)
#define SSD_ST_B(br_) do { _Pragma("unroll") for (int q = 0; q < 4; ++q) { const int tl_ = (tt >> 4) + 16 * q; \
            *(LAS u32x4*)(BH + (tl_ >> 5) * 8192 + off_b(tl_ & 31, tt & 15)) = br_[q]; } } while (0)
#define SSD_LD_X(base_, half_, xr_) do { _Pragma("unroll") for (int q = 0; q < 2; ++q) { const int t_ = 64 * (half_) + (tt >> 3) + 32 * q; \
            xr_[q] = *(const u32x4*)(SSD_PB(base_) + (__umul24(SSD_TL(t_), (unsigned)(PJ * 2)) + (unsigned)((PJ_XS + head * HD + (tt & 7) * 8) * 2))); } } while (0)
#define SSD_ST_X(xr_) do { _Pragma("unroll") for (int q = 0; q < 2; ++q) *(LAS u32x4*)(XH + q * 8192 + off_b(tt >> 3, tt & 7)) = xr_[q]; } while (0)
#define SSD_ST_XW(half_, xr_) do { _Pragma("unroll") for (int q = 0; q < 2; ++q) { const float w_ = *(LAS float*)(TAB + T_W + (64 * (half_) + 32 * q + (tt >> 3)) * 4); const u32x4 v_ = xr_[q]; u32x4 o_; \
            o_.x = pk2(fmul1(bf2f(v_.x & 0xffffu), w_), fmul1(bf2f_hi(v_.x), w_)); o_.y = pk2(fmul1(bf2f(v_.y & 0xffffu), w_), fmul1(bf2f_hi(v_.y), w_)); \
            o_.z = pk2(fmul1(bf2f(v_.z & 0xffffu), w_), fmul1(bf2f_hi(v_.z), w_)); o_.w = pk2(fmul1(bf2f(v_.w & 0xffffu), w_), fmul1(bf2f_hi(v_.w), w_)); \
            *(LAS u32x4*)(XH + q * 8192 + off_b(tt >> 3, 8 + (tt & 7))) = o_; } } while (0)
#define SSD_LD_C(base_, cf_) do { const bf16_t* cp_ = (const bf16_t*)(SSD_PB(base_) + (__umul24(SSD_TL(32 * i + l31), (unsigned)(PJ * 2)) + (unsigned)((PJ_C + g * DSTATE + 8 * h) * 2))); \
            _Pragma("unroll") for (int s_ = 0; s_ < 8; ++s_) cf_[s_] = *(const bf16x8*)(cp_ + 16 * s_); } while (0)
#define SSD_TABLES(T, d0_, d1_) do { \
            const float dt0 = softplus_f(d0_ + dbias), dt1 = softplus_f(d1_ + dbias); float v0 = dt0 * Aneg, v1 = dt1 * Aneg; \
            _Pragma("unroll") for (int o = 1; o < 64; o <<= 1) { const float t0 = shup(v0, o, lane), t1 = shup(v1, o, lane); if (lane >= o) { v0 += t0; v1 += t1; } } \
            const float tot0 = rdl(v0, 63); v1 += tot0; const float E0 = rdl(v0, 31), E2 = rdl(v1, 31), E3 = rdl(v1, 63); \
            const float eb0 = lane < 32 ? E0 : tot0, eb1 = lane < 32 ? E2 : E3; \
            T[T_ACUM / 4 + lane] = v0; T[T_ACUM / 4 + 64 + lane] = v1; T[T_DT / 4 + lane] = dt0; T[T_DT / 4 + 64 + lane] = dt1; \
            T[T_RF / 4 + lane] = dt0 * __expf(eb0 - v0); T[T_RF / 4 + 64 + lane] = dt1 * __expf(eb1 - v1); \
            T[T_W / 4 + lane] = dt0 * __expf(E3 - v0); T[T_W / 4 + 64 + lane] = dt1 * __expf(E3 - v1); \
            T[T_EAC / 4 + lane] = __expf(v0); T[T_EAC / 4 + 64 + lane] = __expf(v1); \
            if (lane == 0) { T[T_E / 4 + 0] = E0; T[T_E / 4 + 1] = tot0; T[T_E / 4 + 2] = E2; T[T_E / 4 + 3] = E3; } } while (0)
#define SSD_LD_DT(base_, d0_, d1_) do { if (tabwave) { const char* db_ = (const char*)dtb + (size_t)(base_) * (NDT * 4) + (d * NH + head) * 4; d0_ = *(const float*)(db_ + __umul24(SSD_TL(lane), (unsigned)(NDT * 4))); d1_ = *(const float*)(db_ + __umul24(SSD_TL(lane + 64), (unsigned)(NDT * 4))); } } while (0)
        int base = SSD_BASE(0);
        u32x4 br[4], xr[2]; bf16x8 cf[8]; float dr0 = 0.f, dr1 = 0.f;
        { float d00 = 0.f, d01 = 0.f; SSD_LD_DT(base, d00, d01); SSD_LD_B(base, 0, br); SSD_LD_X(base, 0, xr); SSD_LD_C(base, cf);
          { const int b1_ = SSD_BASE(1); SSD_LD_DT(b1_, dr0, dr1); }
          if (tabwave) { LAS float* T0 = (LAS float*)(lb + OFF_TAB); SSD_TABLES(T0, d00, d01); } }
        __syncthreads();
        for (int k = 0; k < NCHUNK; ++k) {
#define SSD_RELANE() do { lane = opaque_i(lane0); tt = wi * 64 + lane; h = lane >> 5; l31 = lane & 31; tq = (lane & 15) >> 2; tp = lane & 3; tblk = (lane >> 4) & 1; } while (0)
            SSD_RELANE();
            const int nbase = (k + 1 < NCHUNK) ? SSD_BASE(k + 1) : base;
            LAS unsigned char* TAB = lb + OFF_TAB + (k & 1) * TABSZ;
            const int n2base = (k + 2 < NCHUNK) ? SSD_BASE(k + 2) : nbase;
            SSD_ST_B(br); SSD_ST_X(xr);
            SSD_ST_XW(0, xr);
            SSD_LD_B(base, 1, br); SSD_LD_X(base, 1, xr);
            const unsigned lbase = las_int(lb);
            unsigned LBt = lbase + off_b(l31, h);
            f32x16 ya[2];
#pragma unroll
            for (int r = 0; r < 16; ++r) { ya[0][r] = 0.f; ya[1][r] = 0.f; }
#pragma unroll
            for (int s_ = 0; s_ < 8; ++s_)
#pragma unroll
                for (int pt = 0; pt < 2; ++pt) { const bf16x8 sb = *(const LAS bf16x8*)las_ptr((LBt ^ (unsigned)(s_ << 5)) + OFF_SIMG + pt * 8192); ya[pt] = MFMA32(cf[s_], sb, ya[pt]); }
            {
                const float eend = __expf(*(LAS float*)(TAB + T_E + 12));
#pragma unroll
                for (int q = 0; q < 4; ++q) { const f32x4 ea = *(LAS f32x4*)(TAB + T_EAC + (32 * i + 8 * q + 4 * h) * 4);
#pragma unroll
                    for (int e = 0; e < 4; ++e) { ya[0][4 * q + e] = fmul1(ya[0][4 * q + e], ea[e]); ya[1][4 * q + e] = fmul1(ya[1][4 * q + e], ea[e]); } }
#pragma unroll
                for (int r = 0; r < 16; ++r) { st[0][r] = fmul1(st[0][r], eend); st[1][r] = fmul1(st[1][r], eend); }
            }
            const float al = *(LAS float*)(TAB + T_ACUM + (32 * i + l31) * 4);
            __syncthreads();
            SSD_RELANE();
#define SSD_TILE_BASES() do { const unsigned c2_ = 2u * tblk + (tp >> 1), o8_ = 8u * (tp & 1); LBt = lbase + off_b(l31, h); \
                GXt = lbase + off_b(4 * h + tq, c2_) + o8_; UBt = lbase + off_b(8 * h + tq, 4 * nb + c2_) + o8_; XWt = lbase + off_b(8 * h + tq, 8 + c2_) + o8_; } while (0)
            unsigned GXt, UBt, XWt;
            SSD_TILE_BASES();
#pragma unroll
            for (int hh = 0; hh < 2; ++hh) {
                if (hh == 1) {
                    __syncthreads();
                    SSD_ST_B(br); SSD_ST_X(xr); SSD_ST_XW(1, xr);
                    if (k + 1 < NCHUNK) { SSD_LD_B(nbase, 0, br); SSD_LD_X(nbase, 0, xr); }
                    __syncthreads();
                    SSD_RELANE();
                    SSD_TILE_BASES();
                    if (tabwave) { LAS float* Tn = (LAS float*)(lb + OFF_TAB + ((k + 1) & 1) * TABSZ); SSD_TABLES(Tn, dr0, dr1); }
                    SSD_LD_DT(n2base, dr0, dr1);
                }
#pragma unroll
                for (int jj = 0; jj < 2; ++jj) {
                    const int j = 2 * hh + jj;
                    LAS unsigned char* bt = BH + jj * 8192; LAS unsigned char* xt = XH + jj * 8192;
                    if (j <= i) {
                        f32x16 cb;
#pragma unroll
                        for (int r = 0; r < 16; ++r) cb[r] = 0.f;
#pragma unroll
                        for (int s_ = 0; s_ < 8; ++s_) { const bf16x8 ba = *(const LAS bf16x8*)las_ptr((LBt ^ (unsigned)(s_ << 5)) + OFF_BH + jj * 8192); cb = MFMA32(ba, cf[s_], cb); }
                        bf16x8 xb0[2];
#pragma unroll
                        for (int pt = 0; pt < 2; ++pt)
                            xb0[pt] = trpair(las_ptr((GXt ^ (unsigned)(64 * pt)) + OFF_XH + jj * 8192), las_ptr((GXt ^ (unsigned)(64 * pt) ^ 32u) + 2048 + OFF_XH + jj * 8192));
                        if (j < i) {
                            const float fl = __expf(al - *(LAS float*)(TAB + T_E + j * 4));
#pragma unroll
                            for (int q = 0; q < 4; ++q) { const f32x4 rf = *(LAS f32x4*)(TAB + T_RF + (32 * j + 8 * q + 4 * h) * 4);
#pragma unroll
                                for (int e = 0; e < 4; ++e) cb[4 * q + e] = fmul1(cb[4 * q + e], fmul1(rf[e], fl)); }
                        } else {
#pragma unroll
                            for (int q = 0; q < 4; ++q) { const f32x4 as = *(LAS f32x4*)(TAB + T_ACUM + (32 * j + 8 * q + 4 * h) * 4), ds = *(LAS f32x4*)(TAB + T_DT + (32 * j + 8 * q + 4 * h) * 4);
#pragma unroll
                                for (int e = 0; e < 4; ++e) { const int sl = 8 * q + 4 * h + e; float v = fmul1(fmul1(cb[4 * q + e], ds[e]), __expf(fminf(al - as[e], 0.f)));
                                    v = sl <= l31 ? v : 0.f; v += sl == l31 ? dskip : 0.f; cb[4 * q + e] = v; } }
                        }
#pragma unroll
                        for (int ks = 0; ks < 2; ++ks) {
                            f32x8 gv;
#pragma unroll
                            for (int e = 0; e < 8; ++e) gv[e] = cb[8 * ks + e];
                            const bf16x8 ga = __builtin_bit_cast(bf16x8, __builtin_convertvector(gv, bf16v8));
#pragma unroll
                            for (int pt = 0; pt < 2; ++pt) {
                                const bf16x8 xb = ks == 0 ? xb0[pt] : trpair(las_ptr((GXt ^ (unsigned)(64 * pt)) + 4096 + OFF_XH + jj * 8192), las_ptr((GXt ^ (unsigned)(64 * pt) ^ 32u) + 4096 + 2048 + OFF_XH + jj * 8192));
                                ya[pt] = MFMA32(ga, xb, ya[pt]); }
                        }
                    }
#pragma unroll
                    for (int ks = 0; ks < 2; ++ks) {
                        const bf16x8 ab = trpair(las_ptr(UBt + 4096 * ks + OFF_BH + jj * 8192), las_ptr((UBt ^ 16u) + 1024 + 4096 * ks + OFF_BH + jj * 8192));
#pragma unroll
                        for (int pt = 0; pt < 2; ++pt) {
                            const bf16x8 xw = trpair(las_ptr((XWt ^ (unsigned)(64 * pt)) + 4096 * ks + OFF_XH + jj * 8192), las_ptr((XWt ^ (unsigned)(64 * pt) ^ 16u) + 1024 + 4096 * ks + OFF_XH + jj * 8192));
                            st[pt] = MFMA32(ab, xw, st[pt]); }
                    }
                }
            }
            const int rbase = base;
            if (k + 1 < NCHUNK) { base = nbase; SSD_LD_C(base, cf); }
            SSD_RELANE();
            const bool first_vis = (k == 0 || (k >= 2 && k <= 9));
            u32x4 sv[4];
            if (!first_vis) {
#pragma unroll
                for (int q = 0; q < 4; ++q) { const int e = tt + 256 * q, l = e >> 3, ch = e & 7; sv[q] = *(const u32x4*)(SSD_SB(rbase) + (__umul24(SSD_TL(l), (unsigned)(DSSD * 2)) + (unsigned)((head * HD + ch * 8) * 2))); }
            }
            const unsigned FBt = lbase + off_b(l31, 4 * nb) + 8 * h;
#pragma unroll
            for (int pt = 0; pt < 2; ++pt)
#pragma unroll
                for (int q = 0; q < 4; ++q) { u32x2 o; o.x = pk2(st[pt][4 * q], st[pt][4 * q + 1]); o.y = pk2(st[pt][4 * q + 2], st[pt][4 * q + 3]);
                    *(LAS u32x2*)las_ptr((FBt ^ (unsigned)(16 * q)) + OFF_SIMG + pt * 8192) = o; }
#pragma unroll
            for (int pt = 0; pt < 2; ++pt)
#pragma unroll
                for (int r2 = 0; r2 < 8; ++r2) { const unsigned v = pk2(ya[pt][2 * r2], ya[pt][2 * r2 + 1]);
                    *(LAS bf16_t*)(YST + ((32 * i + crow(2 * r2, h)) * 64 + 32 * pt + l31) * 2) = (bf16_t)(v & 0xffffu);
                    *(LAS bf16_t*)(YST + ((32 * i + crow(2 * r2 + 1, h)) * 64 + 32 * pt + l31) * 2) = (bf16_t)(v >> 16); }
            __syncthreads();
            SSD_RELANE();
            if (first_vis) {
#pragma unroll
                for (int q = 0; q < 4; ++q) { const int e = tt + 256 * q, l = e >> 3, ch = e & 7;
                    *(u32x4*)(SSD_SB(rbase) + (__umul24(SSD_TL(l), (unsigned)(DSSD * 2)) + (unsigned)((head * HD + ch * 8) * 2))) = *(LAS u32x4*)(YST + l * 128 + ch * 16); }
            } else {
#pragma unroll
                for (int q = 0; q < 4; ++q) { const int e = tt + 256 * q, l = e >> 3, ch = e & 7;
                    const u32x4 yv = *(LAS u32x4*)(YST + l * 128 + ch * 16), s4 = sv[q]; u32x4 o;
                    o.x = pk2(fadd1(bf2f(yv.x & 0xffffu), bf2f(s4.x & 0xffffu)), fadd1(bf2f_hi(yv.x), bf2f_hi(s4.x))); o.y = pk2(fadd1(bf2f(yv.y & 0xffffu), bf2f(s4.y & 0xffffu)), fadd1(bf2f_hi(yv.y), bf2f_hi(s4.y)));
                    o.z = pk2(fadd1(bf2f(yv.z & 0xffffu), bf2f(s4.z & 0xffffu)), fadd1(bf2f_hi(yv.z), bf2f_hi(s4.z))); o.w = pk2(fadd1(bf2f(yv.w & 0xffffu), bf2f(s4.w & 0xffffu)), fadd1(bf2f_hi(yv.w), bf2f_hi(s4.w)));
                    bf16_t* sp_ = (bf16_t*)(SSD_SB(rbase) + (__umul24(SSD_TL(l), (unsigned)(DSSD * 2)) + (unsigned)((head * HD + ch * 8) * 2)));
                    if (k == 1) ST16_WT(sp_, o);
                    else *(u32x4*)sp_ = o; }
            }
            if (k == 1) cnt_signal_wt((unsigned*)(p.ws + WS_CTL) + CW_CTXDONE, p.wv);
        }
    }
#undef SSD_RELANE
#undef SSD_TILE_BASES
#undef SSD_BASE
#undef SSD_ROW
#undef SSD_TL
#undef SSD_PB
#undef SSD_SB
#undef SSD_LD_B
#undef SSD_ST_B
#undef SSD_LD_X
#undef SSD_ST_X
#undef SSD_ST_XW
#undef SSD_LD_C
#undef SSD_LD_DT
#undef SSD_TABLES
}

}

__device__ __forceinline__ void ph_gnorm(const Params& p, int layer, int row_lo, int row_hi, int bid, int G) {
    const int tid = TIDX, lane = tid & 63; const int gw = bid * 8 + (tid >> 6), NGW = G * 8;
    bf16_t* proj = (bf16_t*)(p.ws + WS_PROJ); const float* nw = p.ssd_norm_w + layer * DSSD;
    const bf16_t* ysum = (const bf16_t*)(p.ws + WS_STASH);
    constexpr int RB = 3;
    if (bid < 0) return;
    for (int r0 = row_lo + gw * RB; r0 < row_hi; r0 += NGW * RB) {
        u32x4 v[RB][3]; float gs[RB][4];
#pragma unroll
        for (int u = 0; u < RB; ++u)
#pragma unroll
            for (int j = 0; j < 3; ++j) { const size_t rw = (size_t)(r0 + u < row_hi ? r0 + u : row_hi - 1);
                const u32x4 y = *(const u32x4*)(ysum + rw * DSSD + (lane + 64 * j) * 8), z = *(const u32x4*)(proj + rw * PJ + PJ_ZS + (lane + 64 * j) * 8);
                u32x4 gq;
                gq.x = pk2(bf2f(y.x & 0xffffu) * silu_f(bf2f(z.x & 0xffffu)), bf2f_hi(y.x) * silu_f(bf2f_hi(z.x))); gq.y = pk2(bf2f(y.y & 0xffffu) * silu_f(bf2f(z.y & 0xffffu)), bf2f_hi(y.y) * silu_f(bf2f_hi(z.y)));
                gq.z = pk2(bf2f(y.z & 0xffffu) * silu_f(bf2f(z.z & 0xffffu)), bf2f_hi(y.z) * silu_f(bf2f_hi(z.z))); gq.w = pk2(bf2f(y.w & 0xffffu) * silu_f(bf2f(z.w & 0xffffu)), bf2f_hi(y.w) * silu_f(bf2f_hi(z.w)));
                v[u][j] = gq; }
#pragma unroll
        for (int u = 0; u < RB; ++u) { float ss[3];
#pragma unroll
            for (int j = 0; j < 3; ++j) { const unsigned w4[4] = {v[u][j].x, v[u][j].y, v[u][j].z, v[u][j].w}; float a = 0.f;
#pragma unroll
                for (int e = 0; e < 4; ++e) { const float lo = bf2f(w4[e] & 0xffffu), hi = bf2f_hi(w4[e]); a += lo * lo + hi * hi; }
                ss[j] = a; }
#pragma unroll
            for (int g = 0; g < 4; ++g) { float a = 0.f;
#pragma unroll
                for (int j = 0; j < 3; ++j) { const int c = lane + 64 * j; a += (c / 48 == g) ? ss[j] : 0.f; }
                gs[u][g] = a; } }
#pragma unroll
        for (int o = 1; o < 64; o <<= 1) {
#pragma unroll
            for (int u = 0; u < RB; ++u)
#pragma unroll
                for (int g = 0; g < 4; ++g) gs[u][g] += shx(gs[u][g], o, lane); }
#pragma unroll
        for (int u = 0; u < RB; ++u) {
#pragma unroll
            for (int g = 0; g < 4; ++g) gs[u][g] = rsqrtf(gs[u][g] * (1.f / 384.f) + EPS);
#pragma unroll
            for (int j = 0; j < 3; ++j) { const int c = lane + 64 * j, g = c / 48; const float rinv = g == 0 ? gs[u][0] : (g == 1 ? gs[u][1] : (g == 2 ? gs[u][2] : gs[u][3]));
                const f32x4 w0 = *(const f32x4*)(nw + c * 8), w1 = *(const f32x4*)(nw + c * 8 + 4); u32x4 o;
                o.x = pk2(bf2f(v[u][j].x & 0xffffu) * rinv * w0[0], bf2f_hi(v[u][j].x) * rinv * w0[1]); o.y = pk2(bf2f(v[u][j].y & 0xffffu) * rinv * w0[2], bf2f_hi(v[u][j].y) * rinv * w0[3]);
                o.z = pk2(bf2f(v[u][j].z & 0xffffu) * rinv * w1[0], bf2f_hi(v[u][j].z) * rinv * w1[1]); o.w = pk2(bf2f(v[u][j].w & 0xffffu) * rinv * w1[2], bf2f_hi(v[u][j].w) * rinv * w1[3]);
                if (r0 + u < row_hi) *(u32x4*)(proj + (size_t)(r0 + u) * PJ + PJ_ZS + c * 8) = o; } }
    }
}

__device__ __forceinline__ void ph_final(const Params& p, int bid, int G) {
    const int lane = TIDX & 63; const int gw = bid * 8 + (TIDX >> 6), NGW = G * 8;
    f32x4 w[4];
#pragma unroll
    for (int j = 0; j < 4; ++j) w[j] = *(const f32x4*)(p.final_norm_w + j * 256 + lane * 4);
    constexpr int RB = 2;
    for (int row = gw * RB; row < MLAT; row += NGW * RB) {
        float* src = p.out + (size_t)row * DM;
        f32x4 v[RB][4]; float ss[RB];
#pragma unroll
        for (int u = 0; u < RB; ++u)
#pragma unroll
            for (int j = 0; j < 4; ++j) v[u][j] = *(const f32x4*)(src + (size_t)u * DM + j * 256 + lane * 4);
#pragma unroll
        for (int u = 0; u < RB; ++u) { float a = 0.f;
#pragma unroll
            for (int j = 0; j < 4; ++j) a += v[u][j].x * v[u][j].x + v[u][j].y * v[u][j].y + v[u][j].z * v[u][j].z + v[u][j].w * v[u][j].w;
            ss[u] = a; }
#pragma unroll
        for (int o = 1; o < 64; o <<= 1) {
#pragma unroll
            for (int u = 0; u < RB; ++u) ss[u] += shx(ss[u], o, lane); }
#pragma unroll
        for (int u = 0; u < RB; ++u) { const float rinv = rsqrtf(ss[u] * (1.f / DM) + EPS);
#pragma unroll
            for (int j = 0; j < 4; ++j)
                *(f32x4*)(src + (size_t)u * DM + j * 256 + lane * 4) = (f32x4){v[u][j].x * rinv * w[j].x, v[u][j].y * rinv * w[j].y, v[u][j].z * rinv * w[j].z, v[u][j].w * rinv * w[j].w}; }
    }
}


#define XB_TMO      128
#define XB_XCNT(j)  (256  + 64 * (j))
#define XB_XSUB(j)  (1280 + 64 * (j))
#define XB_XGEN(j)  (2304 + 64 * (j))
#define XB_TOP      3328
#define XB_TOPGEN   3392
#define XCD_BAR_WORDS 3456
#define XB_SPIN_CAP (1u << 18)
__device__ __forceinline__ unsigned xb_ld(unsigned* p)              { return __hip_atomic_load(p, __ATOMIC_RELAXED, __HIP_MEMORY_SCOPE_AGENT); }
__device__ __forceinline__ unsigned xb_add(unsigned* p, unsigned v) { return __hip_atomic_fetch_add(p, v, __ATOMIC_RELAXED, __HIP_MEMORY_SCOPE_AGENT); }
__device__ __forceinline__ unsigned xb_xcc_id() { return (unsigned)__builtin_amdgcn_s_getreg((3 << 11) | 20) & 0xFu; }
#define XB_SPIN(cond, bar) do { unsigned _sp = 0; while (cond) { __builtin_amdgcn_s_sleep(1); \
    if ((++_sp & 255u) == 0u) { if (xb_ld(&(bar)[XB_TMO])) break; if (_sp > XB_SPIN_CAP) { atomicAdd(&(bar)[XB_TMO], 1u); break; } } } } while (0)
struct XcdBarrier { unsigned* bar; unsigned x; volatile __attribute__((address_space(3))) unsigned* st; int wv; };
__device__ __forceinline__ XcdBarrier xcd_barrier_post(unsigned* bar, volatile __attribute__((address_space(3))) unsigned* st, int wv) {
    XcdBarrier b; b.bar = bar; b.x = xb_xcc_id(); b.st = st; b.wv = wv;
    if (wv == 0 && lane_id() == 0) (void)xb_add(&bar[XB_XCNT(b.x)], 1u);
    return b;
}
__device__ __forceinline__ void xcd_barrier_complete(unsigned* bar, unsigned x, unsigned& nloc, unsigned& nx) {
    const unsigned G = gridDim.x * gridDim.y * gridDim.z;
    unsigned sum, cnt, mine, sp = 0u;
    for (;;) {
        sum = 0u; cnt = 0u; mine = 0u;
#pragma unroll
        for (unsigned j = 0; j < 16; ++j) { const unsigned c = xb_ld(&bar[XB_XCNT(j)]); sum += c; cnt += (c > 0u) ? 1u : 0u; mine = (j == x) ? c : mine; }
        if (sum == G) break;
        __builtin_amdgcn_s_sleep(1);
        if ((++sp & 255u) == 0u) { if (xb_ld(&bar[XB_TMO])) break; if (sp > XB_SPIN_CAP) { atomicAdd(&bar[XB_TMO], 1u); break; } }
    }
    nloc = mine > 0u ? mine : 1u; nx = cnt > 0u ? cnt : 1u;
}
__device__ __forceinline__ void xcd_barrier(const XcdBarrier& b) {
    asm volatile("s_waitcnt vmcnt(0)" ::: "memory");
    __syncthreads();
    if (b.wv == 0 && lane_id() == 0) {
        unsigned* bar = b.bar;
        __builtin_amdgcn_s_waitcnt(0);
        unsigned nloc = b.st[0], nx = b.st[1];
        if (nloc == 0u) { xcd_barrier_complete(bar, b.x, nloc, nx); b.st[0] = nloc; b.st[1] = nx; }
        const unsigned old = xb_add(&bar[XB_XSUB(b.x)], 1u);
        const unsigned gen = old / nloc;
        if (old + 1u == (gen + 1u) * nloc) {
            __builtin_amdgcn_fence(__ATOMIC_RELEASE, "agent");
            asm volatile("s_waitcnt vmcnt(0)" ::: "memory");
            const unsigned og = xb_add(&bar[XB_TOP], 1u);
            const unsigned tg = og / nx;
            if (og + 1u == (tg + 1u) * nx) xb_add(&bar[XB_TOPGEN], 1u);
            else XB_SPIN(xb_ld(&bar[XB_TOPGEN]) == tg, bar);
            __builtin_amdgcn_fence(__ATOMIC_ACQUIRE, "agent");
            xb_add(&bar[XB_XGEN(b.x)], 1u);
            asm volatile("s_waitcnt vmcnt(0)" ::: "memory");
        } else {
            XB_SPIN(xb_ld(&bar[XB_XGEN(b.x)]) == gen, bar);
            __builtin_amdgcn_fence(__ATOMIC_ACQUIRE, "agent");
            asm volatile("s_waitcnt vmcnt(0)" ::: "memory");
        }
    }
    __syncthreads();
}

constexpr int NSUB = 6;
constexpr int NPHASE = 2 + NSUB * DEPTH;
__global__ void __launch_bounds__(NT, 2) mega(Params p) {
    extern __shared__ __attribute__((aligned(16))) unsigned char smem[];
    cg::grid_group grid = cg::this_grid();
    const int bid = blockIdx.x, G = gridDim.x;
    volatile __attribute__((address_space(3))) unsigned* lds_st = (volatile __attribute__((address_space(3))) unsigned*)((__attribute__((address_space(3))) unsigned char*)smem + LDS_BYTES - 64);
    const int wv = __builtin_amdgcn_readfirstlane((int)threadIdx.x >> 6);
    if (wv == 0 && lane_id() < 16) lds_st[lane_id()] = 0u;
    __syncthreads();
    const XcdBarrier xbar = xcd_barrier_post((unsigned*)(p.ws + WS_CTL), lds_st, wv);
    const bool fuse = __builtin_amdgcn_readfirstlane(p.fuse_final) != 0;
    for (int ph = p.ph_lo; ph < p.ph_hi; ++ph) {
        Params q = p; q.wv = wv;
#define fgemm_all(...) fgemm_all_(q.wv, __VA_ARGS__)
        unsigned char* ws = q.ws;
        bf16_t* H = (bf16_t*)(ws + WS_H); bf16_t* PQ = H; bf16_t* PROJ = (bf16_t*)(ws + WS_PROJ); bf16_t* UT = (bf16_t*)(ws + WS_UT); float* DT = (float*)(ws + WS_DT);
        bf16_t* W1 = (bf16_t*)(ws + WS_W1); bf16_t* WU = (bf16_t*)(ws + WS_WU); bf16_t* WO = (bf16_t*)(ws + WS_WO); bf16_t* WF = (bf16_t*)(ws + WS_WF);
        bf16_t* DFT = (bf16_t*)(ws + WS_DFT); bf16_t* DFTC = (bf16_t*)(ws + WS_DFTC);
        float* XC = (float*)(ws + WS_XC); const float* MOD = (const float*)(ws + WS_MOD);
        if (ph == 0) { ph_mod(q, smem, bid, G); ph_dftgen(q, (bid + G - 192) % G, G); ph_convert(q, smem, 0, 5, (bid + 144) % G, G); }
        else if (ph == NPHASE - 1) { ph_final(q, bid, G); }
        else {
            const int i = (ph - 1) / NSUB, sub = (ph - 1) % NSUB;
            if (sub == 0 && i > 0 && fuse) continue;
            if (sub == 0) { ph_norm(q, i, bid, G); }
            else if (sub == 1) {
                int first = fgemm_all(smem, H, DM, W1, DM, MTOT, N1, DM, pg8::EpiProj{PROJ, DT}, 0, bid, G);
                fgemm_all(smem, WU, DM, H, DM, 512, MTOT, DM, pg8::EpiUt{UT}, first, bid, G);
            } else if (sub == 2) {
                ph_conv(q, smem, i, 0, 16 * 80, bid, G);
                ph_convert(q, smem, i, 2, bid, G);
                if (i + 1 < DEPTH) ph_convert(q, smem, i + 1, 1, (bid + G - 128) % G, G);
            } else if (sub == 3) {
                const int nI = NB * NH;
                ssd::ph_ssd(q, smem, i, bid, G);
                { const int cb_ = G > nI ? bid - nI : bid, cg_ = G > nI ? G - nI : G;
                  if (cb_ >= 0) {
                      int first = fgemm_all(smem, DFT, SEQ, UT, SEQ, SEQ, NB * 512, SEQ, pg8::EpiPQ{PQ, 0, SEQ, 0.00276213586f  }, 0, cb_, cg_);
                      fgemm_all(smem, DFTC, CTXL, UT + (size_t)NB * 512 * SEQ, CTXL, CTXL, NB * 512, CTXL, pg8::EpiPQ{PQ, MLAT, CTXL, 0.0078125f  }, cg_ >= 64 ? 32 : first, cb_, cg_);
                      ph_dft_row0(q, cb_ * 8 + q.wv, cg_ * 8);
                      if (i + 1 < DEPTH && G > nI) {
                          unsigned* ctl = (unsigned*)(q.ws + WS_CTL);
                          cnt_signal(ctl + CW_IDLE, q.wv);
                          if (cg_ >= 64) ph_convert(q, smem, i + 1, 4, cb_ >= 16 ? cb_ - 16 : -1, cg_ - 16); else ph_convert(q, smem, i + 1, 4, cb_, cg_);
                          cnt_wait(ctl + CW_IDLE, (unsigned)(cg_ * (i + 1)), q.wv);
                          fgemm_all(smem, PQ, 1024, WF + (size_t)(i & 1) * 512 * 1024, 1024, MCTX, 512, 1024, pg8::EpiFl{PROJ, q.b_fourier + i * 512}, 0, cb_, cg_, MLAT);
                          cnt_wait(ctl + CW_CTXDONE, (unsigned)(nI * (i + 1)), q.wv);
                          ph_gnorm(q, i, MLAT, MTOT, (cb_ + cg_ - 16) % cg_, cg_);
                      }
                  } }
            }
            else if (sub == 4) {
                if (i + 1 < DEPTH && G <= NB * NH) {
                    ph_convert(q, smem, i + 1, 4, bid, G);
                    fgemm_all(smem, PQ, 1024, WF + (size_t)(i & 1) * 512 * 1024, 1024, MCTX, 512, 1024, pg8::EpiFl{PROJ, q.b_fourier + i * 512}, 0, bid, G, MLAT);
                    ph_gnorm(q, i, MLAT, MTOT, bid, G);
                    xcd_barrier(xbar);
                }
                const int nctx = (i + 1 < DEPTH) ? (MCTX / 256) * (DM / 256) : 0;
                const bool split = nctx > 0 && nctx < G;
                const int ob = split ? (bid < nctx ? bid : -1) : bid, og = split ? nctx : G;
                const int lb_ = split ? (bid >= nctx ? bid - nctx : -1) : bid, lg = split ? G - nctx : G;
                if (nctx > 0) {
                    if (fuse) fgemm_all(smem, PROJ, PJ, WO, 2048, MCTX, DM, 2048, pg8::EpiOutNorm{i == 0 ? q.x : q.out, q.out, i == 0 ? q.ctx : XC, XC, MOD + (size_t)i * 9 * 3072,
                        q.norm_w + (i + 1) * DM, MOD + (size_t)(i + 1) * 9 * 3072, H, (float*)(ws + WS_RSQ), (unsigned*)(ws + WS_CTL) + CW_PANEL, 4u * (unsigned)(i + 1)}, 0, ob, og, MLAT);
                    else fgemm_all(smem, PROJ, PJ, WO, 2048, MCTX, DM, 2048, pg8::EpiOut{i == 0 ? q.x : q.out, q.out, i == 0 ? q.ctx : XC, XC, MOD + (size_t)i * 9 * 3072}, 0, ob, og, MLAT); }
                fgemm_all(smem, PQ, 1024, WF + (size_t)(i & 1) * 512 * 1024, 1024, MLAT, 512, 1024, pg8::EpiFl{PROJ, q.b_fourier + i * 512}, 0, lb_, lg, 0);
                ph_gnorm(q, i, 0, MLAT, lb_ < 0 ? -1 : (lb_ + lg - 128 % lg) % lg, lg);
            } else {
                if (i + 1 == DEPTH && fuse)
                    fgemm_all(smem, PROJ, PJ, WO, 2048, MLAT, DM, 2048, pg8::EpiOutFin{q.out, q.out, MOD + (size_t)i * 9 * 3072, q.final_norm_w, (float*)(ws + WS_RSQ), (unsigned*)(ws + WS_CTL) + CW_PANEL, 4u * (unsigned)(i + 1)}, 0, bid, G, 0);
                else if (fuse)
                    fgemm_all(smem, PROJ, PJ, WO, 2048, MLAT, DM, 2048, pg8::EpiOutNorm{i == 0 ? q.x : q.out, q.out, i == 0 ? q.ctx : XC, XC, MOD + (size_t)i * 9 * 3072,
                        q.norm_w + (i + 1) * DM, MOD + (size_t)(i + 1) * 9 * 3072, H, (float*)(ws + WS_RSQ), (unsigned*)(ws + WS_CTL) + CW_PANEL, 4u * (unsigned)(i + 1)}, 0, bid, G, 0);
                else
                fgemm_all(smem, PROJ, PJ, WO, 2048, MLAT, DM, 2048, pg8::EpiOut{i == 0 ? q.x : q.out, q.out, i == 0 ? q.ctx : XC, XC, MOD + (size_t)i * 9 * 3072}, 0, bid, G, 0);
            }
        }
        if (ph + 1 < p.ph_hi) { if (ph == p.ph_lo) grid.sync(); else xcd_barrier(xbar); }
    }
}

#undef fgemm_all
extern "C" void kernel_launch(void* const* d_in, const int* in_sizes, int n_in, void* d_out, int out_size, void* d_ws, size_t ws_size, hipStream_t stream) {
    static int grid = 0;
    if (grid == 0) {
        if (n_in != 18 || ws_size < WS_END || out_size != MLAT * DM) { fprintf(stderr, "kernel_launch: unexpected shapes (n_in %d, ws %zu need %zu, out %d)\n", n_in, ws_size, (size_t)WS_END, out_size); grid = -1; return; }
        int dev = 0, cus = 0, per_cu = 0;
        (void)hipGetDevice(&dev); (void)hipDeviceGetAttribute(&cus, hipDeviceAttributeMultiprocessorCount, dev);
        if (hipFuncSetAttribute((const void*)mega, hipFuncAttributeMaxDynamicSharedMemorySize, LDS_BYTES) != hipSuccess) { fprintf(stderr, "kernel_launch: hipFuncSetAttribute failed\n"); grid = -1; return; }
        if (hipOccupancyMaxActiveBlocksPerMultiprocessor(&per_cu, (const void*)mega, NT, LDS_BYTES) != hipSuccess || per_cu < 1) { fprintf(stderr, "kernel_launch: occupancy query says %d\n", per_cu); grid = -1; return; }
        grid = cus;
    }
    if (grid < 0) return;
    Params p{};
    const float** f = (const float**)&p;
    for (int i = 0; i < 18; ++i) f[i] = (const float*)d_in[i];
    p.out = (float*)d_out; p.ws = (unsigned char*)d_ws; p.ph_lo = 0;
    p.fuse_final = (DEPTH > 1 && grid >= (MLAT / 256) * (DM / 256)) ? 1 : 0;
    p.ph_hi = NPHASE - p.fuse_final;
    if (hipMemsetAsync((char*)d_ws + WS_CTL, 0, 65536, stream) != hipSuccess) { fprintf(stderr, "kernel_launch: memset of control words failed\n"); return; }
    void* args[] = {&p};
    hipError_t e = hipLaunchCooperativeKernel((const void*)mega, dim3(grid), dim3(NT), args, LDS_BYTES, stream);
    if (e != hipSuccess) fprintf(stderr, "kernel_launch: cooperative launch failed: %s (grid %d)\n", hipGetErrorString(e), grid);
}
```

Before: 2.384 ms.

## Split-K context out-projection, rebalance conv/gnorm work, tune SSD scan and conv stores

The context output-projection GEMM is split in two along K. One set of blocks writes partial sums to a workspace buffer and bumps a counter. The other set polls that counter and adds the partials before the fused norm epilogue, which lets more blocks work on the small context GEMM. The conv phase gets a balanced iteration order for 256 blocks and writes paired rows as 16-byte stores using DPP lane swaps. Part of the convert work moves into the GEMM phase, and gnorm is rebalanced across idle blocks. The SSD scan drops redundant guards, the exp clamp and relane calls, and the gnorm weights are hoisted into registers. This adds spin-wait risk and extra workspace traffic.

```diff
diff --git a/kernel.hip b/kernel.hip
--- a/kernel.hip
+++ b/kernel.hip
@@ -2,6 +2,7 @@
 #include <hip/hip_cooperative_groups.h>
 #include <cstdio>
 #include <cstdint>
+#include <type_traits>
 namespace cg = cooperative_groups;
 
 typedef unsigned short bf16_t;
@@ -38,7 +39,8 @@
 constexpr size_t WS_DFT  = al256(WS_WF + (size_t)2 * 512 * 1024 * 2);
 constexpr size_t WS_DFTC = al256(WS_DFT + (size_t)2048 * 2048 * 2);
 constexpr size_t WS_RSQ  = al256(WS_DFTC + (size_t)256 * 256 * 2);
-constexpr size_t WS_END  = al256(WS_RSQ + (size_t)MTOT * 4 * 4);
+constexpr size_t WS_PART = al256(WS_RSQ + (size_t)MTOT * 4 * 4);
+constexpr size_t WS_END  = al256(WS_PART + (size_t)32 * 8 * 32 * 256 * 4);
 static_assert(WS_END <= (size_t)338690048, "workspace map exceeds 4 x the largest tensor");
 
 struct Params {
@@ -254,6 +256,7 @@
     }
 }
 
+constexpr int CW_PARTK = 12928;
 constexpr int CW_PANEL = 8320;
 namespace pg8 {
 #define PG8_LAS __attribute__((address_space(3)))
@@ -278,6 +281,8 @@
 };
 __device__ __forceinline__ unsigned cvt_pk_bf16(float lo, float hi) { unsigned r; asm volatile("v_cvt_pk_bf16_f32 %0, %1, %2" : "=v"(r) : "v"(lo), "v"(hi)); return r; }
 
+template <class T, class = void> struct has_pre : std::false_type {};
+template <class T> struct has_pre<T, std::void_t<decltype(&T::pre)>> : std::true_type {};
 template <class Epi>
 __device__ __forceinline__ void gemm_phase(PG8_LAS unsigned char* lds, const Gemm g, const StaticOrder& S, const Epi& E, int wv) {
     const int tid = TIDX_W(wv), wid = __builtin_amdgcn_readfirstlane(tid >> 6), lane = tid & 63, wr = wid >> 2, wc = wid & 3, fr = lane & 15, fq = lane >> 4;
@@ -339,6 +344,7 @@
             PG8_WAIT_V(8); PG8_WAIT_L(0); PG8_BAR; PG8_MMA(1, 0, At, B0); PG8_MMA(1, 1, At, B1); PG8_BAR; PG8_SCHED;
         }
         if (wr == 0) PG8_BAR;
+        if constexpr (has_pre<Epi>::value) E.pre(acc, cur, wr, wc, lane_id());
         E(acc, cur, wr, wc, lane_id(), lds + EPI_LDS + wid * EPI_WAVE);
         if (!has_next) break;
 #pragma unroll
@@ -585,6 +591,38 @@
                     for (int bj = 0; bj < 2; ++bj) { const f32x4 v = xn[ai][m][bj][s_];
                         u32x2 o; o.x = cvt_pk_bf16(v.x * ri * gw[bj].x + s0[bj].x, v.y * ri * gw[bj].y + s0[bj].y); o.y = cvt_pk_bf16(v.z * ri * gw[bj].z + s0[bj].z, v.w * ri * gw[bj].w + s0[bj].w);
                         *(u32x2*)(Hn + (size_t)(u.pm * BM + rl) * DM + col0 + bj * HALF) = o; } }
+    } };
+struct EpiPart { static constexpr bool PERM = false; float* part; unsigned* pcnt;
+    __device__ __forceinline__ void operator()(const AccT& acc, const Unit& u, int wr, int wc, int lane_, PG8_LAS unsigned char*) const {
+        const int lane = opaque_i(lane_), wid = wr * 4 + wc, tid = wid * 64 + lane, unit = (u.pm - MLAT / BM) * 4 + u.pn;
+        float* q0 = part + (size_t)(unit * 8 + wid) * 32 * 256 + lane * 4;
+#pragma unroll
+        for (int ai = 0; ai < 2; ++ai)
+#pragma unroll
+            for (int bj = 0; bj < 2; ++bj)
+#pragma unroll
+                for (int m = 0; m < 4; ++m)
+#pragma unroll
+                    for (int n = 0; n < 2; ++n) { float* q = q0 + (((ai * 2 + bj) * 4 + m) * 2 + n) * 256; ST16_WT(q, acc[ai][bj][m][n]); }
+        asm volatile("s_waitcnt vmcnt(0)" ::: "memory"); __builtin_amdgcn_s_barrier();
+        if (tid == 0) (void)__hip_atomic_fetch_add(pcnt + 64 * unit, 1u, __ATOMIC_RELAXED, __HIP_MEMORY_SCOPE_AGENT);
+    } };
+struct EpiOutNormK2 : EpiOutNorm { const float* part; unsigned* pcnt; unsigned ptarget;
+    __device__ __forceinline__ void pre(AccT& acc, const Unit& u, int wr, int wc, int lane_) const {
+        const int lane = opaque_i(lane_), wid = wr * 4 + wc, tid = wid * 64 + lane, unit = (u.pm - MLAT / BM) * 4 + u.pn;
+        if (tid == 0) { unsigned sp = 0; while (__hip_atomic_load(pcnt + 64 * unit, __ATOMIC_RELAXED, __HIP_MEMORY_SCOPE_AGENT) < ptarget) { __builtin_amdgcn_s_sleep(2); if (++sp > (1u << 21)) break; } }
+        __builtin_amdgcn_s_barrier(); asm volatile("" ::: "memory");
+        const float* q0 = part + (size_t)(unit * 8 + wid) * 32 * 256 + lane * 4;
+#pragma unroll
+        for (int ai = 0; ai < 2; ++ai)
+#pragma unroll
+            for (int bj = 0; bj < 2; ++bj)
+#pragma unroll
+                for (int m = 0; m < 4; m += 2) {
+                    const float* q = q0 + (((ai * 2 + bj) * 4 + m) * 2) * 256; f32x4 t0, t1, t2, t3;
+                    asm volatile("global_load_dwordx4 %0, %4, off sc1\n\tglobal_load_dwordx4 %1, %4, off offset:1024 sc1\n\tglobal_load_dwordx4 %2, %4, off offset:2048 sc1\n\tglobal_load_dwordx4 %3, %4, off offset:3072 sc1\n\ts_waitcnt vmcnt(0)"
+                                 : "=&v"(t0), "=&v"(t1), "=&v"(t2), "=&v"(t3) : "v"(q) : "memory");
+                    acc[ai][bj][m][0] += t0; acc[ai][bj][m][1] += t1; acc[ai][bj][m + 1][0] += t2; acc[ai][bj][m + 1][1] += t3; }
     } };
 struct EpiOutFin { static constexpr bool PERM = false; const float* xsrc; float* out; const float* mod; const float* fw; float* rsq; unsigned* cnt; unsigned target;
     __device__ __forceinline__ void operator()(const AccT& acc, const Unit& u, int wr, int wc, int lane_, PG8_LAS unsigned char* xl) const {
@@ -689,9 +727,11 @@
             if (rr == 0 || rr == CH_ - 1 || cc == 0 || cc == CW - 1) { const unsigned z_ = (unsigned)opaque_i(0); const u32x4 zv = (u32x4){z_, z_, z_, z_};
                 *(u32x4*)(smem + s * 64) = zv; *(u32x4*)(smem + s * 64 + 16) = zv; *(u32x4*)(smem + s * 64 + 32) = zv; *(u32x4*)(smem + s * 64 + 48) = zv; } }
     }
+    const bool bal = (G == 256 && it0 == 0 && it1 == 16 * NCB);
+#define CONV_NEXT(it_) (!bal ? (it_) + G : (it_) >= 8 * NCB ? (it_) + 128 : (it_) + 256 < 8 * NCB ? (it_) + 256 : bid >= 128 ? 8 * NCB + bid - 128 : it1)
     int it = it0 + bid;
     if (it < lat_end) CONV_ISSUE(it);
-    for (; it < it1; it += G) {
+    for (; it < it1; it = CONV_NEXT(it)) {
         const int sq = it / NCB, cblk = CONV_CBLK(it % NCB);
         int L, rows, cols, row0;
         if (sq < 8) { L = SEQ; rows = SEQ / GRIDW; cols = GRIDW; row0 = sq * SEQ; } else { L = CTXL; rows = 1; cols = CTXL; row0 = MLAT + (sq - 8) * CTXL; }
@@ -703,7 +743,7 @@
             for (int e = tid; e < L * 4; e += NT) { const int t = e >> 2, q = e & 3; *(u32x4*)(smem + t * 64 + q * 16) = *(const u32x4*)(base + (size_t)t * PJ + q * 8); }
         }
         __syncthreads();
-        if (it + G < lat_end) CONV_ISSUE(it + G);
+        { const int nx_ = CONV_NEXT(it); if (nx_ < lat_end) CONV_ISSUE(nx_); }
         const int ch = cblk * 32 + cq * 4;
         float w[9][4], bias[4];
 #pragma unroll
@@ -720,18 +760,25 @@
                 dst_[0][0] = bf2f(v0_.x & 0xffffu); dst_[0][1] = bf2f_hi(v0_.x); dst_[0][2] = bf2f(v0_.y & 0xffffu); dst_[0][3] = bf2f_hi(v0_.y); \
                 dst_[1][0] = bf2f(v1_.x & 0xffffu); dst_[1][1] = bf2f_hi(v1_.x); dst_[1][2] = bf2f(v1_.y & 0xffffu); dst_[1][3] = bf2f_hi(v1_.y); \
                 dst_[2][0] = bf2f(v2_.x & 0xffffu); dst_[2][1] = bf2f_hi(v2_.x); dst_[2][2] = bf2f(v2_.y & 0xffffu); dst_[2][3] = bf2f_hi(v2_.y); } while (0)
-#define CONV_STEP(r_, T_, M_, B_) do { CONV_LD(B_, (r_) + 2); float a_[4] = {bias[0], bias[1], bias[2], bias[3]}; \
-                _Pragma("unroll") for (int j = 0; j < 3; ++j) _Pragma("unroll") for (int e = 0; e < 4; ++e) a_[e] += w[j][e] * T_[j][e] + w[3 + j][e] * M_[j][e] + w[6 + j][e] * B_[j][e]; \
-                u32x2 o_; o_.x = pk2(silu_f(a_[0]), silu_f(a_[1])); o_.y = pk2(silu_f(a_[2]), silu_f(a_[3])); \
-                *(u32x2*)(base + (size_t)((r_) * GRIDW + c) * PJ + cq * 4) = o_; } while (0)
+#define CONV_ROW(o_, r_, T_, M_, B_) do { CONV_LD(B_, (r_) + 2); float a_[4] = {bias[0], bias[1], bias[2], bias[3]}; \
+                _Pragma("unroll") for (int j = 0; j < 3; ++j) _Pragma("unroll") for (int e = 0; e < 4; ++e) a_[e] = __builtin_fmaf(w[6 + j][e], B_[j][e], __builtin_fmaf(w[3 + j][e], M_[j][e], __builtin_fmaf(w[j][e], T_[j][e], a_[e])));   \
+                o_.x = pk2(silu_f(a_[0]), silu_f(a_[1])); o_.y = pk2(silu_f(a_[2]), silu_f(a_[3])); } while (0)
+#define CONV_PAIR(r_, A0_, A1_, A2_) do { u32x2 oa_, ob_; CONV_ROW(oa_, (r_), A0_, A1_, A2_); CONV_ROW(ob_, (r_) + 1, A1_, A2_, A0_); \
+                const unsigned sx_ = odd ? oa_.x : ob_.x, sy_ = odd ? oa_.y : ob_.y; \
+                const unsigned rx_ = (unsigned)__builtin_amdgcn_update_dpp(0, (int)sx_, 0xB1, 0xf, 0xf, false), ry_ = (unsigned)__builtin_amdgcn_update_dpp(0, (int)sy_, 0xB1, 0xf, 0xf, false); \
+                u32x4 o4_; o4_.x = odd ? rx_ : oa_.x; o4_.y = odd ? ry_ : oa_.y; o4_.z = odd ? ob_.x : rx_; o4_.w = odd ? ob_.y : ry_; \
+                *(u32x4*)(base + (size_t)(((r_) + odd) * GRIDW + c) * PJ + (cq & 6) * 4) = o4_; } while (0)
+            const int odd = cq & 1;
             CONV_LD(W0, 0); CONV_LD(W1, 1);
-            for (int r = 0; r < SEQ / GRIDW; r += 3) {
-                CONV_STEP(r, W0, W1, W2);
-                if (r + 1 < SEQ / GRIDW) CONV_STEP(r + 1, W1, W2, W0);
-                if (r + 2 < SEQ / GRIDW) CONV_STEP(r + 2, W2, W0, W1);
+            for (int r = 0; r < SEQ / GRIDW - 2; r += 6) {
+                CONV_PAIR(r, W0, W1, W2);
+                CONV_PAIR(r + 2, W2, W0, W1);
+                CONV_PAIR(r + 4, W1, W2, W0);
             }
+            CONV_PAIR(SEQ / GRIDW - 2, W0, W1, W2);
 #undef CONV_LD
-#undef CONV_STEP
+#undef CONV_ROW
+#undef CONV_PAIR
         } else {
             for (int t = tl; t < CTXL; t += 64) {
                 float a[4] = {bias[0], bias[1], bias[2], bias[3]};
@@ -745,6 +792,7 @@
         }
         __syncthreads();
     }
+#undef CONV_NEXT
 #undef CONV_ISSUE
 #undef CONV_CBLK
 }
@@ -813,8 +861,8 @@
 #define SSD_SB(base_) ((char*)stash + (size_t)(base_) * (DSSD * 2))
 #define SSD_LD_B(base_, half_, br_) do { _Pragma("unroll") for (int q = 0; q < 4; ++q) { const int t_ = 64 * (half_) + (tt >> 4) + 16 * q; \
             br_[q] = *(const u32x4*)(SSD_PB(base_) + (__umul24(SSD_TL(t_), (unsigned)(PJ * 2)) + (unsigned)((PJ_B + g * DSTATE + (tt & 15) * 8) * 2))); } } while (0)
-#define SSD_ST_B(br_) do { _Pragma("unroll") for (int q = 0; q < 4; ++q) { const int tl_ = (tt >> 4) + 16 * q; \
-            *(LAS u32x4*)(BH + (tl_ >> 5) * 8192 + off_b(tl_ & 31, tt & 15)) = br_[q]; } } while (0)
+#define SSD_ST_B(br_) do { LAS unsigned char* sb_ = BH + off_b(tt >> 4, tt & 15);        \
+            _Pragma("unroll") for (int q = 0; q < 4; ++q) *(LAS u32x4*)(sb_ + q * 4096) = br_[q]; } while (0)
 #define SSD_LD_X(base_, half_, xr_) do { _Pragma("unroll") for (int q = 0; q < 2; ++q) { const int t_ = 64 * (half_) + (tt >> 3) + 32 * q; \
             xr_[q] = *(const u32x4*)(SSD_PB(base_) + (__umul24(SSD_TL(t_), (unsigned)(PJ * 2)) + (unsigned)((PJ_XS + head * HD + (tt & 7) * 8) * 2))); } } while (0)
 #define SSD_ST_X(xr_) do { _Pragma("unroll") for (int q = 0; q < 2; ++q) *(LAS u32x4*)(XH + q * 8192 + off_b(tt >> 3, tt & 7)) = xr_[q]; } while (0)
@@ -870,9 +918,9 @@
             }
             const float al = *(LAS float*)(TAB + T_ACUM + (32 * i + l31) * 4);
             __syncthreads();
-            SSD_RELANE();
+
 #define SSD_TILE_BASES() do { const unsigned c2_ = 2u * tblk + (tp >> 1), o8_ = 8u * (tp & 1); LBt = lbase + off_b(l31, h); \
-                GXt = lbase + off_b(4 * h + tq, c2_) + o8_; UBt = lbase + off_b(8 * h + tq, 4 * nb + c2_) + o8_; XWt = lbase + off_b(8 * h + tq, 8 + c2_) + o8_; } while (0)
+                GXt = lbase + off_b(4 * h + tq, c2_) + o8_; const unsigned ub_ = lbase + off_b(8 * h + tq, c2_) + o8_; UBt = ub_ ^ (64u * (unsigned)nb); XWt = ub_ ^ 128u; } while (0)
             unsigned GXt, UBt, XWt;
             SSD_TILE_BASES();
 #pragma unroll
@@ -880,7 +928,7 @@
                 if (hh == 1) {
                     __syncthreads();
                     SSD_ST_B(br); SSD_ST_X(xr); SSD_ST_XW(1, xr);
-                    if (k + 1 < NCHUNK) { SSD_LD_B(nbase, 0, br); SSD_LD_X(nbase, 0, xr); }
+                    SSD_LD_B(nbase, 0, br); SSD_LD_X(nbase, 0, xr);
                     __syncthreads();
                     SSD_RELANE();
                     SSD_TILE_BASES();
@@ -911,8 +959,13 @@
 #pragma unroll
                             for (int q = 0; q < 4; ++q) { const f32x4 as = *(LAS f32x4*)(TAB + T_ACUM + (32 * j + 8 * q + 4 * h) * 4), ds = *(LAS f32x4*)(TAB + T_DT + (32 * j + 8 * q + 4 * h) * 4);
 #pragma unroll
-                                for (int e = 0; e < 4; ++e) { const int sl = 8 * q + 4 * h + e; float v = fmul1(fmul1(cb[4 * q + e], ds[e]), __expf(fminf(al - as[e], 0.f)));
-                                    v = sl <= l31 ? v : 0.f; v += sl == l31 ? dskip : 0.f; cb[4 * q + e] = v; } }
+                                for (int e = 0; e < 4; ++e) { const int sl = 8 * q + 4 * h + e; const float v = fmul1(fmul1(cb[4 * q + e], ds[e]), __expf(al - as[e]));
+                                    cb[4 * q + e] = sl <= l31 ? v : 0.f; } }
+                            if (d == 0) {
+#pragma unroll
+                                for (int q = 0; q < 4; ++q)
+#pragma unroll
+                                    for (int e = 0; e < 4; ++e) cb[4 * q + e] += (8 * q + 4 * h + e == l31) ? dskip : 0.f; }
                         }
 #pragma unroll
                         for (int ks = 0; ks < 2; ++ks) {
@@ -937,42 +990,39 @@
                 }
             }
             const int rbase = base;
-            if (k + 1 < NCHUNK) { base = nbase; SSD_LD_C(base, cf); }
-            SSD_RELANE();
+            base = nbase; SSD_LD_C(base, cf);
+
             const bool first_vis = (k == 0 || (k >= 2 && k <= 9));
-            u32x4 sv[4];
-            if (!first_vis) {
-#pragma unroll
-                for (int q = 0; q < 4; ++q) { const int e = tt + 256 * q, l = e >> 3, ch = e & 7; sv[q] = *(const u32x4*)(SSD_SB(rbase) + (__umul24(SSD_TL(l), (unsigned)(DSSD * 2)) + (unsigned)((head * HD + ch * 8) * 2))); }
-            }
-            const unsigned FBt = lbase + off_b(l31, 4 * nb) + 8 * h;
-#pragma unroll
-            for (int pt = 0; pt < 2; ++pt)
-#pragma unroll
-                for (int q = 0; q < 4; ++q) { u32x2 o; o.x = pk2(st[pt][4 * q], st[pt][4 * q + 1]); o.y = pk2(st[pt][4 * q + 2], st[pt][4 * q + 3]);
-                    *(LAS u32x2*)las_ptr((FBt ^ (unsigned)(16 * q)) + OFF_SIMG + pt * 8192) = o; }
-#pragma unroll
-            for (int pt = 0; pt < 2; ++pt)
-#pragma unroll
-                for (int r2 = 0; r2 < 8; ++r2) { const unsigned v = pk2(ya[pt][2 * r2], ya[pt][2 * r2 + 1]);
-                    *(LAS bf16_t*)(YST + ((32 * i + crow(2 * r2, h)) * 64 + 32 * pt + l31) * 2) = (bf16_t)(v & 0xffffu);
-                    *(LAS bf16_t*)(YST + ((32 * i + crow(2 * r2 + 1, h)) * 64 + 32 * pt + l31) * 2) = (bf16_t)(v >> 16); }
-            __syncthreads();
-            SSD_RELANE();
+#define SSD_PHASE_F() do { const unsigned FBt = lbase + off_b(l31, 4 * nb) + 8 * h; \
+                _Pragma("unroll") for (int pt = 0; pt < 2; ++pt) _Pragma("unroll") for (int q = 0; q < 4; ++q) { u32x2 o; o.x = pk2(st[pt][4 * q], st[pt][4 * q + 1]); o.y = pk2(st[pt][4 * q + 2], st[pt][4 * q + 3]); \
+                    *(LAS u32x2*)las_ptr((FBt ^ (unsigned)(16 * q)) + OFF_SIMG + pt * 8192) = o; } \
+                _Pragma("unroll") for (int pt = 0; pt < 2; ++pt) _Pragma("unroll") for (int r2 = 0; r2 < 8; ++r2) { const unsigned v = pk2(ya[pt][2 * r2], ya[pt][2 * r2 + 1]);        \
+                    *(LAS bf16_t*)(YST + ((32 * i + crow(2 * r2, h)) * 64 + 32 * pt + l31) * 2) = (bf16_t)(v & 0xffffu); \
+                    *(LAS bf16_t*)(YST + ((32 * i + crow(2 * r2 + 1, h)) * 64 + 32 * pt + l31) * 2) = (bf16_t)(v >> 16); } \
+                __syncthreads(); } while (0)
             if (first_vis) {
+                SSD_PHASE_F();
 #pragma unroll
                 for (int q = 0; q < 4; ++q) { const int e = tt + 256 * q, l = e >> 3, ch = e & 7;
                     *(u32x4*)(SSD_SB(rbase) + (__umul24(SSD_TL(l), (unsigned)(DSSD * 2)) + (unsigned)((head * HD + ch * 8) * 2))) = *(LAS u32x4*)(YST + l * 128 + ch * 16); }
             } else {
+                u32x4 sv[4];
+#pragma unroll
+                for (int q = 0; q < 4; ++q) { const int e = tt + 256 * q, l = e >> 3, ch = e & 7; sv[q] = *(const u32x4*)(SSD_SB(rbase) + (__umul24(SSD_TL(l), (unsigned)(DSSD * 2)) + (unsigned)((head * HD + ch * 8) * 2))); }
+                SSD_PHASE_F();
 #pragma unroll
                 for (int q = 0; q < 4; ++q) { const int e = tt + 256 * q, l = e >> 3, ch = e & 7;
                     const u32x4 yv = *(LAS u32x4*)(YST + l * 128 + ch * 16), s4 = sv[q]; u32x4 o;
                     o.x = pk2(fadd1(bf2f(yv.x & 0xffffu), bf2f(s4.x & 0xffffu)), fadd1(bf2f_hi(yv.x), bf2f_hi(s4.x))); o.y = pk2(fadd1(bf2f(yv.y & 0xffffu), bf2f(s4.y & 0xffffu)), fadd1(bf2f_hi(yv.y), bf2f_hi(s4.y)));
                     o.z = pk2(fadd1(bf2f(yv.z & 0xffffu), bf2f(s4.z & 0xffffu)), fadd1(bf2f_hi(yv.z), bf2f_hi(s4.z))); o.w = pk2(fadd1(bf2f(yv.w & 0xffffu), bf2f(s4.w & 0xffffu)), fadd1(bf2f_hi(yv.w), bf2f_hi(s4.w)));
+                    sv[q] = o; }
+#pragma unroll
+                for (int q = 0; q < 4; ++q) { const int e = tt + 256 * q, l = e >> 3, ch = e & 7;
                     bf16_t* sp_ = (bf16_t*)(SSD_SB(rbase) + (__umul24(SSD_TL(l), (unsigned)(DSSD * 2)) + (unsigned)((head * HD + ch * 8) * 2)));
-                    if (k == 1) ST16_WT(sp_, o);
-                    else *(u32x4*)sp_ = o; }
+                    if (k == 1) ST16_WT(sp_, sv[q]);
+                    else *(u32x4*)sp_ = sv[q]; }
             }
+#undef SSD_PHASE_F
             if (k == 1) cnt_signal_wt((unsigned*)(p.ws + WS_CTL) + CW_CTXDONE, p.wv);
         }
     }
@@ -1003,6 +1053,9 @@
     if (bid < 0) return;
     for (int r0 = row_lo + gw * RB; r0 < row_hi; r0 += NGW * RB) {
         u32x4 v[RB][3]; float gs[RB][4];
+        f32x4 wv[3][2];
+#pragma unroll
+        for (int j = 0; j < 3; ++j) { wv[j][0] = *(const f32x4*)(nw + (lane + 64 * j) * 8); wv[j][1] = *(const f32x4*)(nw + (lane + 64 * j) * 8 + 4); }
 #pragma unroll
         for (int u = 0; u < RB; ++u)
 #pragma unroll
@@ -1036,7 +1089,7 @@
             for (int g = 0; g < 4; ++g) gs[u][g] = rsqrtf(gs[u][g] * (1.f / 384.f) + EPS);
 #pragma unroll
             for (int j = 0; j < 3; ++j) { const int c = lane + 64 * j, g = c / 48; const float rinv = g == 0 ? gs[u][0] : (g == 1 ? gs[u][1] : (g == 2 ? gs[u][2] : gs[u][3]));
-                const f32x4 w0 = *(const f32x4*)(nw + c * 8), w1 = *(const f32x4*)(nw + c * 8 + 4); u32x4 o;
+                const f32x4 w0 = wv[j][0], w1 = wv[j][1]; u32x4 o;
                 o.x = pk2(bf2f(v[u][j].x & 0xffffu) * rinv * w0[0], bf2f_hi(v[u][j].x) * rinv * w0[1]); o.y = pk2(bf2f(v[u][j].y & 0xffffu) * rinv * w0[2], bf2f_hi(v[u][j].y) * rinv * w0[3]);
                 o.z = pk2(bf2f(v[u][j].z & 0xffffu) * rinv * w1[0], bf2f_hi(v[u][j].z) * rinv * w1[1]); o.w = pk2(bf2f(v[u][j].w & 0xffffu) * rinv * w1[2], bf2f_hi(v[u][j].w) * rinv * w1[3]);
                 if (r0 + u < row_hi) *(u32x4*)(proj + (size_t)(r0 + u) * PJ + PJ_ZS + c * 8) = o; } }
@@ -1164,9 +1217,10 @@
             else if (sub == 1) {
                 int first = fgemm_all(smem, H, DM, W1, DM, MTOT, N1, DM, pg8::EpiProj{PROJ, DT}, 0, bid, G);
                 fgemm_all(smem, WU, DM, H, DM, 512, MTOT, DM, pg8::EpiUt{UT}, first, bid, G);
+                if (G == 256) ph_convert(q, smem, i, 2, bid >= 232 ? bid - 232 : -1, 24);
             } else if (sub == 2) {
                 ph_conv(q, smem, i, 0, 16 * 80, bid, G);
-                ph_convert(q, smem, i, 2, bid, G);
+                if (G != 256) ph_convert(q, smem, i, 2, bid, G);
                 if (i + 1 < DEPTH) ph_convert(q, smem, i + 1, 1, (bid + G - 128) % G, G);
             } else if (sub == 3) {
                 const int nI = NB * NH;
@@ -1195,15 +1249,28 @@
                     xcd_barrier(xbar);
                 }
                 const int nctx = (i + 1 < DEPTH) ? (MCTX / 256) * (DM / 256) : 0;
-                const bool split = nctx > 0 && nctx < G;
-                const int ob = split ? (bid < nctx ? bid : -1) : bid, og = split ? nctx : G;
-                const int lb_ = split ? (bid >= nctx ? bid - nctx : -1) : bid, lg = split ? G - nctx : G;
+                const bool k2 = fuse && nctx > 0 && 2 * nctx + (MLAT / 256) * 2 <= G;
+                const int nob = k2 ? 2 * nctx : nctx;
+                const bool split = nctx > 0 && nob < G;
+                const int ob = split ? (bid < nob ? bid : -1) : bid, og = split ? nctx : G;
+                const int lb_ = split ? (bid >= nob ? bid - nob : -1) : bid, lg = split ? G - nob : G;
                 if (nctx > 0) {
-                    if (fuse) fgemm_all(smem, PROJ, PJ, WO, 2048, MCTX, DM, 2048, pg8::EpiOutNorm{i == 0 ? q.x : q.out, q.out, i == 0 ? q.ctx : XC, XC, MOD + (size_t)i * 9 * 3072,
+                    if (k2) {
+                        if (ob >= 0 && ob < nctx)
+                            fgemm_all(smem, PROJ, PJ, WO, 2048, MCTX, DM, 1024, pg8::EpiPart{(float*)(ws + WS_PART), (unsigned*)(ws + WS_CTL) + CW_PARTK}, 0, ob, og, MLAT);
+                        else if (ob >= nctx)
+                            fgemm_all(smem, PROJ + 1024, PJ, WO + 1024, 2048, MCTX, DM, 1024, pg8::EpiOutNormK2{{i == 0 ? q.x : q.out, q.out, i == 0 ? q.ctx : XC, XC, MOD + (size_t)i * 9 * 3072,
+                                q.norm_w + (i + 1) * DM, MOD + (size_t)(i + 1) * 9 * 3072, H, (float*)(ws + WS_RSQ), (unsigned*)(ws + WS_CTL) + CW_PANEL, 4u * (unsigned)(i + 1)},
+                                (const float*)(ws + WS_PART), (unsigned*)(ws + WS_CTL) + CW_PARTK, (unsigned)(i + 1)}, 0, ob - nctx, og, MLAT);
+                    } else if (fuse) fgemm_all(smem, PROJ, PJ, WO, 2048, MCTX, DM, 2048, pg8::EpiOutNorm{i == 0 ? q.x : q.out, q.out, i == 0 ? q.ctx : XC, XC, MOD + (size_t)i * 9 * 3072,
                         q.norm_w + (i + 1) * DM, MOD + (size_t)(i + 1) * 9 * 3072, H, (float*)(ws + WS_RSQ), (unsigned*)(ws + WS_CTL) + CW_PANEL, 4u * (unsigned)(i + 1)}, 0, ob, og, MLAT);
                     else fgemm_all(smem, PROJ, PJ, WO, 2048, MCTX, DM, 2048, pg8::EpiOut{i == 0 ? q.x : q.out, q.out, i == 0 ? q.ctx : XC, XC, MOD + (size_t)i * 9 * 3072}, 0, ob, og, MLAT); }
                 fgemm_all(smem, PQ, 1024, WF + (size_t)(i & 1) * 512 * 1024, 1024, MLAT, 512, 1024, pg8::EpiFl{PROJ, q.b_fourier + i * 512}, 0, lb_, lg, 0);
-                ph_gnorm(q, i, 0, MLAT, lb_ < 0 ? -1 : (lb_ + lg - 128 % lg) % lg, lg);
+                {
+                  constexpr int nfl = (MLAT / 256) * (512 / 256);
+                  if (G == 256 && lg > nfl) { const int na = lg - nfl, ra = na * 24 * (na >= 128 ? 5 : 7);
+                      if (lb_ >= nfl) ph_gnorm(q, i, 0, ra, lb_ - nfl, na); else if (lb_ >= 0) ph_gnorm(q, i, ra, MLAT, lb_, nfl); }
+                  else ph_gnorm(q, i, 0, MLAT, lb_ < 0 ? -1 : (lb_ + lg - 128 % lg) % lg, lg); }
             } else {
                 if (i + 1 == DEPTH && fuse)
                     fgemm_all(smem, PROJ, PJ, WO, 2048, MLAT, DM, 2048, pg8::EpiOutFin{q.out, q.out, MOD + (size_t)i * 9 * 3072, q.final_norm_w, (float*)(ws + WS_RSQ), (unsigned*)(ws + WS_CTL) + CW_PANEL, 4u * (unsigned)(i + 1)}, 0, bid, G, 0);
```

Result: faster. 2.322 ms (median of 2 runs) (-2.6%).
